# Kernel tuning notes

Hardware: AMD Instinct MI355X
Metric: run time of the kernel (lower is better)

## Reference

```python
"""Hybrid diffusion / flow-matching backbone layer over latent tokens (one trunk layer).

Two parallel token mixers (multi-head latent attention with low-rank KV and a
decoupled 2-D rotary key; differential attention with a learned lambda) read the
same adaLN-modulated input through ONE combined input projection. Each branch
has a Mamba-style SiLU gate path, is projected to D_MODEL, the two branches are
merged with per-channel sigmoid gates (Griffin-style), then one output
projection. Post-LayerNorm with DeepNorm residual scaling. Context tokens form
an un-noised prefix through the same weights (modulated by c_ctx, reading only
context); latent queries attend in one softmax to all latent + all context keys.

Inputs:  x (BATCH, SEQ, D_MODEL), c (BATCH, D_MODEL), ctx (BATCH, CTX_LEN, D_MODEL),
         c_ctx (D_MODEL,), plus per-layer weights stacked along a leading DEPTH axis.
Output:  latent stream (BATCH, SEQ, D_MODEL).
"""
import math
import jax, jax.numpy as jnp
from jax import lax
import numpy as np

D_MODEL = 1024
BATCH = 8
SEQ = 8192
DEPTH = 1

CTX_LEN = 256
GRID_W = 64
ROPE_THETA = 10000.0
Q_BLOCK = 128
LN_EPS = 1e-5
RMS_EPS = 1e-6
SUBLN_EPS = 1e-5

MLA_HEADS = 8
MLA_NOPE = 64
MLA_ROPE = 32
MLA_V = 64
MLA_Q_LORA = 384
MLA_KV_LORA = 256
MLA_WIDTH = MLA_HEADS * MLA_V
MLA_SCALE = (MLA_NOPE + MLA_ROPE) ** -0.5

DIFF_HEADS = 4
DIFF_HD = 64
DIFF_WIDTH = DIFF_HEADS * 2 * DIFF_HD
DIFF_SCALE = DIFF_HD ** -0.5

IN_SPLITS = (
    MLA_Q_LORA,
    MLA_KV_LORA,
    MLA_ROPE,
    MLA_WIDTH,
    DIFF_WIDTH,
    DIFF_WIDTH,
    DIFF_WIDTH,
    DIFF_WIDTH,
    2 * D_MODEL,
)
N_IN = sum(IN_SPLITS)
IN_OFFSETS = tuple(int(o) for o in np.cumsum(IN_SPLITS)[:-1])

ALPHA = (2 * DEPTH) ** 0.25
BETA = (8 * DEPTH) ** -0.25


def _rms_norm(x, w, eps):
    x32 = x.astype(jnp.float32)
    y = x32 * lax.rsqrt(jnp.mean(x32 * x32, axis=-1, keepdims=True) + eps)
    return y.astype(x.dtype) * w


def _layer_norm(x, g, b):
    x32 = x.astype(jnp.float32)
    mu = jnp.mean(x32, axis=-1, keepdims=True)
    var = jnp.mean(jnp.square(x32 - mu), axis=-1, keepdims=True)
    return ((x32 - mu) * lax.rsqrt(var + LN_EPS)).astype(x.dtype) * g + b


def _rope_1d(x, pos):
    half = x.shape[-1] // 2
    inv = ROPE_THETA ** (-jnp.arange(half, dtype=jnp.float32) / half)
    ang = pos[:, None] * inv[None, :]
    cos = jnp.cos(ang).astype(x.dtype)
    sin = jnp.sin(ang).astype(x.dtype)
    x1, x2 = x[..., :half], x[..., half:]
    return jnp.concatenate([x1 * cos - x2 * sin, x1 * sin + x2 * cos], axis=-1)


def _rope_2d(x, row, col):
    half = x.shape[-1] // 2
    return jnp.concatenate([_rope_1d(x[..., :half], row), _rope_1d(x[..., half:], col)], axis=-1)


def _blockwise(fn, qs):
    b, h, s, _ = qs[0].shape
    blocks = tuple(q.reshape(b, h, s // Q_BLOCK, Q_BLOCK, q.shape[-1]).transpose(2, 0, 1, 3, 4) for q in qs)
    out = lax.map(lambda qb: fn(*qb), blocks)
    n = out.shape[0]
    return out.transpose(1, 2, 0, 3, 4).reshape(b, h, n * Q_BLOCK, out.shape[-1])


def _softmax_attend(q, k, v, scale):
    s = jnp.einsum('bhqd,bhkd->bhqk', q, k).astype(jnp.float32) * scale
    p = jax.nn.softmax(s, axis=-1).astype(v.dtype)
    return jnp.einsum('bhqk,bhkd->bhqd', p, v)


def _diff_attend(q1, q2, k1, k2, v, lam, scale):
    s1 = jnp.einsum('bhqd,bhkd->bhqk', q1, k1).astype(jnp.float32) * scale
    s2 = jnp.einsum('bhqd,bhkd->bhqk', q2, k2).astype(jnp.float32) * scale
    p = jax.nn.softmax(s1, axis=-1) - lam * jax.nn.softmax(s2, axis=-1)
    return jnp.einsum('bhqk,bhkd->bhqd', p.astype(v.dtype), v)


def _branch_inputs(p, q_norm, kv_norm, w_uq, w_ukv, row, col):
    """Per-group transforms on the combined projection p (B, S, N_IN).
    row/col None -> context tokens (no position)."""
    c_q, c_kv, k_r, gate_a, dq, dk, dv, gate_d, merge = jnp.split(p, IN_OFFSETS, axis=-1)
    b, s, _ = p.shape
    q = jnp.einsum('bsr,rhd->bhsd', _rms_norm(c_q, q_norm, RMS_EPS),
                   w_uq.reshape(MLA_Q_LORA, MLA_HEADS, MLA_NOPE + MLA_ROPE))
    kv = jnp.einsum('bsr,rhd->bhsd', _rms_norm(c_kv, kv_norm, RMS_EPS),
                    w_ukv.reshape(MLA_KV_LORA, MLA_HEADS, MLA_NOPE + MLA_V))
    q_nope, q_rope = q[..., :MLA_NOPE], q[..., MLA_NOPE:]
    k_nope, v_mla = kv[..., :MLA_NOPE], kv[..., MLA_NOPE:]
    k_r = k_r[:, None]
    dq = dq.reshape(b, s, DIFF_HEADS, 2, DIFF_HD).transpose(0, 2, 3, 1, 4)
    dk = dk.reshape(b, s, DIFF_HEADS, 2, DIFF_HD).transpose(0, 2, 3, 1, 4)
    dv = dv.reshape(b, s, DIFF_HEADS, 2 * DIFF_HD).transpose(0, 2, 1, 3)
    if row is not None:
        q_rope = _rope_2d(q_rope, row, col)
        k_r = _rope_2d(k_r, row, col)
        dq = _rope_2d(dq, row, col)
        dk = _rope_2d(dk, row, col)
    q_mla = jnp.concatenate([q_nope, q_rope], axis=-1)
    k_mla = jnp.concatenate([k_nope, jnp.broadcast_to(k_r, k_nope.shape[:-1] + (MLA_ROPE,))], axis=-1)
    return (q_mla, k_mla, v_mla, dq, dk, dv), (gate_a, gate_d, merge)


def _mix(q_mla, k_mla, v_mla, dq, dk, dv, gates, lam, lam_init, diff_subln, w_oa, w_ob, w_out):
    gate_a, gate_d, merge = gates
    b, s = gate_a.shape[0], gate_a.shape[1]
    o_a = _blockwise(lambda q: _softmax_attend(q, k_mla, v_mla, MLA_SCALE), (q_mla,))
    k1, k2 = dk[:, :, 0], dk[:, :, 1]
    o_d = _blockwise(lambda q1, q2: _diff_attend(q1, q2, k1, k2, dv, lam, DIFF_SCALE),
                     (dq[:, :, 0], dq[:, :, 1]))
    o_d = _rms_norm(o_d, diff_subln, SUBLN_EPS) * (1.0 - lam_init)
    o_a = o_a.transpose(0, 2, 1, 3).reshape(b, s, MLA_WIDTH)
    o_d = o_d.transpose(0, 2, 1, 3).reshape(b, s, DIFF_WIDTH)
    y_a = (o_a * jax.nn.silu(gate_a)) @ w_oa
    y_d = (o_d * jax.nn.silu(gate_d)) @ w_ob
    m_a, m_d = merge[..., :D_MODEL], merge[..., D_MODEL:]
    return (jax.nn.sigmoid(m_a) * y_a + jax.nn.sigmoid(m_d) * y_d) @ w_out


def setup_inputs(seed: int = 0) -> dict:
    key = jax.random.key(seed)
    ks = jax.random.split(key, 20)
    nrm = lambda k, shape, s: jax.random.normal(k, shape, jnp.float32) * s
    L, D = DEPTH, D_MODEL
    return {
        "x": nrm(ks[0], (BATCH, SEQ, D), 1.0),
        "c": nrm(ks[1], (BATCH, D), 1.0),
        "ctx": nrm(ks[2], (BATCH, CTX_LEN, D), 1.0),
        "c_ctx": nrm(ks[3], (D,), 1.0),
        "w_mod": nrm(ks[4], (L, D, 3 * D), 0.5 * D ** -0.5),
        "b_mod": nrm(ks[5], (L, 3 * D), 0.01),
        "w_in": nrm(ks[6], (L, D, N_IN), D ** -0.5),
        "mla_q_norm": 1.0 + nrm(ks[7], (L, MLA_Q_LORA), 0.01),
        "mla_kv_norm": 1.0 + nrm(ks[8], (L, MLA_KV_LORA), 0.01),
        "w_uq": nrm(ks[9], (L, MLA_Q_LORA, MLA_HEADS * (MLA_NOPE + MLA_ROPE)), MLA_Q_LORA ** -0.5),
        "w_ukv": nrm(ks[10], (L, MLA_KV_LORA, MLA_HEADS * (MLA_NOPE + MLA_V)), MLA_KV_LORA ** -0.5),
        "diff_lambda": nrm(ks[11], (L, 4, DIFF_HD), 0.1),
        "diff_subln": 1.0 + nrm(ks[12], (L, 2 * DIFF_HD), 0.01),
        "w_oa": nrm(ks[13], (L, MLA_WIDTH, D), BETA * MLA_WIDTH ** -0.5),
        "w_ob": nrm(ks[14], (L, DIFF_WIDTH, D), BETA * DIFF_WIDTH ** -0.5),
        "w_out": nrm(ks[15], (L, D, D), BETA * D ** -0.5),
        "ln_g": 1.0 + nrm(ks[16], (L, D), 0.01),
        "ln_b": nrm(ks[17], (L, D), 0.01),
    }


def reference(x, c, ctx, c_ctx, w_mod, b_mod, w_in, mla_q_norm, mla_kv_norm, w_uq, w_ukv,
              diff_lambda, diff_subln, w_oa, w_ob, w_out, ln_g, ln_b):
    n = x.shape[1]
    ROWS = n // GRID_W
    row = jnp.broadcast_to(jnp.arange(ROWS, dtype=jnp.float32)[:, None], (ROWS, GRID_W)).reshape(-1)
    col = jnp.broadcast_to(jnp.arange(GRID_W, dtype=jnp.float32)[None, :], (ROWS, GRID_W)).reshape(-1)
    for l in range(DEPTH):
        shift, scale, gate = jnp.split(jax.nn.silu(c) @ w_mod[l] + b_mod[l], 3, axis=-1)
        shift_c, scale_c, gate_c = jnp.split(jax.nn.silu(c_ctx) @ w_mod[l] + b_mod[l], 3, axis=-1)
        h = x * (1.0 + scale[:, None]) + shift[:, None]
        h_c = ctx * (1.0 + scale_c) + shift_c
        lat_t, lat_g = _branch_inputs(h @ w_in[l], mla_q_norm[l], mla_kv_norm[l], w_uq[l], w_ukv[l], row, col)
        ctx_t, ctx_g = _branch_inputs(h_c @ w_in[l], mla_q_norm[l], mla_kv_norm[l], w_uq[l], w_ukv[l], None, None)
        lam_init = 0.8 - 0.6 * math.exp(-0.3 * l)
        lq1, lk1, lq2, lk2 = diff_lambda[l, 0], diff_lambda[l, 1], diff_lambda[l, 2], diff_lambda[l, 3]
        lam = (jnp.exp(jnp.sum(lq1 * lk1).astype(jnp.float32))
               - jnp.exp(jnp.sum(lq2 * lk2).astype(jnp.float32)) + lam_init)
        q_mla, k_mla, v_mla, dq, dk, dv = lat_t
        q_mla_c, k_mla_c, v_mla_c, dq_c, dk_c, dv_c = ctx_t
        k_all = jnp.concatenate([k_mla_c, k_mla], axis=2)
        v_all = jnp.concatenate([v_mla_c, v_mla], axis=2)
        dk_all = jnp.concatenate([dk_c, dk], axis=3)
        dv_all = jnp.concatenate([dv_c, dv], axis=2)
        y = _mix(q_mla, k_all, v_all, dq, dk_all, dv_all, lat_g, lam, lam_init,
                 diff_subln[l], w_oa[l], w_ob[l], w_out[l])
        if l + 1 < DEPTH:
            y_c = _mix(q_mla_c, k_mla_c, v_mla_c, dq_c, dk_c, dv_c, ctx_g, lam, lam_init,
                       diff_subln[l], w_oa[l], w_ob[l], w_out[l])
            ctx = _layer_norm(ALPHA * ctx + gate_c * y_c, ln_g[l], ln_b[l])
        x = _layer_norm(ALPHA * x + gate[:, None] * y, ln_g[l], ln_b[l])
    return x
```

## Files before the change

kernel.hip:

```cpp
#include <hip/hip_runtime.h>
#include <hip/hip_cooperative_groups.h>
#include <cstdio>
#include <cstdint>
namespace cg = cooperative_groups;
__device__ __forceinline__ int opq(int v) { asm volatile("" : "+v"(v)); return v; }
__device__ __forceinline__ int lane_id_v() { int l; asm volatile("v_mbcnt_lo_u32_b32 %0, -1, 0\n\tv_mbcnt_hi_u32_b32 %0, -1, %0" : "=v"(l)); return l; }
__device__ __forceinline__ float shflx(float v, int mask) { return __builtin_bit_cast(float, __builtin_amdgcn_ds_bpermute((lane_id_v() ^ mask) << 2, __builtin_bit_cast(int, v))); }
__device__ __forceinline__ float shfli(float v, int idx4) { return __builtin_bit_cast(float, __builtin_amdgcn_ds_bpermute(idx4, __builtin_bit_cast(int, v))); }
namespace pg8 {
#define PG8_LAS __attribute__((address_space(3)))
typedef unsigned short bf16_t;
typedef short bf16x8 __attribute__((ext_vector_type(8)));
typedef float f32x4 __attribute__((ext_vector_type(4)));
typedef unsigned u32x4 __attribute__((ext_vector_type(4)));
constexpr int BM = 256, BK = 64, HALF = 128, HTB = HALF * BK * 2  , STAGE_BYTES = 8 * HTB, NXCD = 8, WGM = 8;

__host__ __device__ __forceinline__ int lds_byte(int r, int c) { const int st = (r >> 4) * 2 + (c >> 5), rr = r & 15, cc = c & 31, ob = rr * 64 + cc * 2; return st * 1024 + (ob ^ (((ob >> 9) & 1) << 5)); }
__host__ __device__ __forceinline__ void stage_rc(int b, int& R, int& C) { const int st = b / 1024, sb = b % 1024, swz = sb ^ (((sb >> 9) & 1) << 5); R = (st >> 1) * 16 + swz / 64; C = (st & 1) * 32 + (swz % 64) / 2; }
__host__ __device__ __forceinline__ int perm32(int rho) { const int n = rho >> 4, i = rho & 15; return 8 * (i >> 2) + 4 * n + (i & 3); }

struct Unit { int pm, pn; };
struct Gemm { const bf16_t* A; const bf16_t* Bt; int M, N, K; };

struct StaticOrder {
    int nM, nN, nwg, G, c;
    __host__ __device__ void init(int M, int N, int G_, int c_) { nM = M / BM; nN = N / BM; nwg = nM * nN; G = G_; c = c_; }
    __host__ __device__ bool next(int i, Unit& u) const {
        const long L = (long)i * G + c; if (L >= nwg) return false;
        int wgid = (int)L; { const int q = nwg / NXCD, r = nwg % NXCD, xcd = wgid % NXCD, off = wgid / NXCD; wgid = (xcd < r ? xcd * (q + 1) : r * (q + 1) + (xcd - r) * q) + off; }
        const int nig = WGM * nN, gid = wgid / nig, fm = gid * WGM, gsz = (nM - fm) < WGM ? (nM - fm) : WGM;
        u.pm = fm + ((wgid % nig) % gsz); u.pn = (wgid % nig) / gsz; return true;
    }
    __device__ __forceinline__ void a_ready(const Unit&) const {}
    __device__ __forceinline__ void done(const Unit&) const {}
};

template <class Epi, class Sched, bool ALIGN_EPI = false, bool SP2 = false>
__device__ __forceinline__ void gemm_phase(PG8_LAS unsigned char* lds, const Gemm g, const Sched& S, const Epi& E, const int wid  ) {
    const int lane = lane_id_v(), tid = wid * 64 + lane, wr = wid >> 2, wc = wid & 3, fr = lane & 15, fq = lane >> 4;
    const int K = g.K, nt = K / BK;
    unsigned voffA[2], voffB[2];
#pragma unroll
    for (int i = 0; i < 2; ++i) { int R, C; stage_rc(tid * 16 + i * 8192, R, C); const int Rb = Epi::PERM ? ((R & ~31) + perm32(R & 31)) : R;
        voffA[i] = (unsigned)(R * K + C) * 2u; voffB[i] = (unsigned)(Rb * K + C) * 2u; }
    const size_t kstep = (size_t)(BK * 2);
    const size_t hstep = (size_t)HALF * K * 2;
    const size_t tstep = 2 * hstep;
    const unsigned ldsw = (unsigned)wid * 1024u;
    const int aoff = lds_byte(wr * 64 + fr, fq * 8), boff = lds_byte(wc * 32 + fr, fq * 8);
#define PG8_SA(b, h) (((b) * 2 + (h)) * HTB)
#define PG8_SB(b, h) ((4 + (b) * 2 + (h)) * HTB)
#define PG8_STAGE(bufoff, gbase, voff) do { _Pragma("unroll") for (int _i = 0; _i < 2; ++_i) \
        __builtin_amdgcn_global_load_lds((const unsigned*)((const char*)(gbase) + (voff)[_i]), (PG8_LAS unsigned*)(lds + (bufoff) + ldsw + _i * 8192), 16, 0, 0); } while (0)
#define PG8_LDA(dst, b, h) do { _Pragma("unroll") for (int m = 0; m < 4; ++m) _Pragma("unroll") for (int k = 0; k < 2; ++k) dst[m][k] = *(const PG8_LAS bf16x8*)(lds + PG8_SA(b, h) + aoff + m * 2048 + k * 1024); } while (0)
#define PG8_LDB(dst, b, h) do { _Pragma("unroll") for (int n = 0; n < 2; ++n) _Pragma("unroll") for (int k = 0; k < 2; ++k) dst[n][k] = *(const PG8_LAS bf16x8*)(lds + PG8_SB(b, h) + boff + n * 2048 + k * 1024); } while (0)
#define PG8_MMA(ai, bj, At, Bt) do { __builtin_amdgcn_s_setprio(1); _Pragma("unroll") for (int m = 0; m < 4; ++m) _Pragma("unroll") for (int n = 0; n < 2; ++n) _Pragma("unroll") for (int k = 0; k < 2; ++k) \
        acc[ai][bj][m][n] = __builtin_amdgcn_mfma_f32_16x16x32_bf16(Bt[n][k], At[m][k], acc[ai][bj][m][n], 0, 0, 0); __builtin_amdgcn_s_setprio(0); } while (0)
#define PG8_WAIT_V(n) asm volatile("s_waitcnt vmcnt(" #n ")" ::: "memory")
#define PG8_WAIT_L(n) asm volatile("s_waitcnt lgkmcnt(" #n ")" ::: "memory")
#define PG8_BAR __builtin_amdgcn_s_barrier()
#define PG8_SCHED __builtin_amdgcn_sched_barrier(0)
    Unit cur, nxt; int ui = 0;
    if (!S.next(0, cur)) return;
    f32x4 acc[2][2][4][2];
#pragma unroll
    for (int a = 0; a < 2; ++a)
#pragma unroll
        for (int b = 0; b < 2; ++b)
#pragma unroll
            for (int m = 0; m < 4; ++m)
#pragma unroll
                for (int n = 0; n < 2; ++n) acc[a][b][m][n] = (f32x4){0.f, 0.f, 0.f, 0.f};
    bf16x8 At[4][2], B0[2][2], B1[2][2];
    const char* cA = (const char*)g.A + (size_t)cur.pm * tstep; const char* cB = (const char*)g.Bt + (size_t)cur.pn * tstep;
    S.a_ready(cur);
    if constexpr (SP2) {
        PG8_STAGE(PG8_SB(0, 0), cB, voffB); PG8_STAGE(PG8_SB(0, 1), cB + hstep, voffB); PG8_STAGE(PG8_SA(0, 0), cA, voffA); PG8_STAGE(PG8_SA(0, 1), cA + hstep, voffA);
        if (wr == 1) PG8_BAR;
        PG8_WAIT_V(2); PG8_BAR;
        PG8_STAGE(PG8_SB(1, 0), cB + kstep, voffB); PG8_STAGE(PG8_SA(1, 0), cA + kstep, voffA); PG8_STAGE(PG8_SB(1, 1), cB + hstep + kstep, voffB);
        PG8_WAIT_V(6); PG8_BAR;
    } else {
        PG8_STAGE(PG8_SB(0, 0), cB, voffB); PG8_STAGE(PG8_SA(0, 0), cA, voffA); PG8_STAGE(PG8_SB(0, 1), cB + hstep, voffB); PG8_STAGE(PG8_SA(0, 1), cA + hstep, voffA);
        if (wr == 1) PG8_BAR;
        PG8_WAIT_V(4); PG8_BAR;
        PG8_STAGE(PG8_SB(1, 0), cB + kstep, voffB); PG8_STAGE(PG8_SA(1, 0), cA + kstep, voffA); PG8_STAGE(PG8_SB(1, 1), cB + hstep + kstep, voffB);
        PG8_WAIT_V(6); PG8_BAR;
    }
    for (;;) {
        const bool has_next = S.next(ui + 1, nxt);
        const char* nA = has_next ? (const char*)g.A + (size_t)nxt.pm * tstep : cA; const char* nB = has_next ? (const char*)g.Bt + (size_t)nxt.pn * tstep : cB;
        for (int t = 0; t < nt; t += 2) {
            const bool last = (t == nt - 2);
            const char* a1 = cA + (size_t)(t + 1) * kstep;
            const char* a2 = last ? nA : cA + (size_t)(t + 2) * kstep; const char* b2 = last ? nB : cB + (size_t)(t + 2) * kstep;
            const char* a3 = a2 + kstep; const char* b3 = b2 + kstep;
            if (last && has_next) S.a_ready(nxt);
            if constexpr (SP2) {
            PG8_LDB(B0, 0, 0); PG8_LDB(B1, 0, 1); PG8_SCHED; PG8_LDA(At, 0, 0); PG8_STAGE(PG8_SA(1, 1), a1 + hstep, voffA);
            PG8_WAIT_V(8); PG8_WAIT_L(0); PG8_BAR; PG8_MMA(0, 0, At, B0); PG8_MMA(0, 1, At, B1); PG8_BAR; PG8_SCHED;
            PG8_LDA(At, 0, 1); PG8_STAGE(PG8_SB(0, 0), b2, voffB); PG8_STAGE(PG8_SB(0, 1), b2 + hstep, voffB); PG8_STAGE(PG8_SA(0, 0), a2, voffA);
            PG8_WAIT_V(8); PG8_WAIT_L(0); PG8_BAR; PG8_MMA(1, 0, At, B0); PG8_MMA(1, 1, At, B1); PG8_BAR; PG8_SCHED;
            PG8_LDB(B0, 1, 0); PG8_LDB(B1, 1, 1); PG8_SCHED; PG8_LDA(At, 1, 0); PG8_STAGE(PG8_SA(0, 1), a2 + hstep, voffA);
            PG8_WAIT_V(8); PG8_WAIT_L(0); PG8_BAR; PG8_MMA(0, 0, At, B0); PG8_MMA(0, 1, At, B1); PG8_BAR; PG8_SCHED;
            PG8_LDA(At, 1, 1); PG8_STAGE(PG8_SB(1, 0), b3, voffB); PG8_STAGE(PG8_SB(1, 1), b3 + hstep, voffB); PG8_STAGE(PG8_SA(1, 0), a3, voffA);
            PG8_WAIT_V(8); PG8_WAIT_L(0); PG8_BAR; PG8_MMA(1, 0, At, B0); PG8_MMA(1, 1, At, B1); PG8_BAR; PG8_SCHED;
            } else {
            PG8_LDB(B0, 0, 0); PG8_SCHED; PG8_LDA(At, 0, 0); PG8_STAGE(PG8_SA(1, 1), a1 + hstep, voffA);
            PG8_WAIT_L(8); PG8_BAR; PG8_WAIT_L(0); PG8_MMA(0, 0, At, B0); PG8_BAR; PG8_SCHED;
            PG8_LDB(B1, 0, 1); PG8_STAGE(PG8_SB(0, 0), b2, voffB);
            PG8_BAR; PG8_WAIT_L(0); PG8_MMA(0, 1, At, B1); PG8_BAR;
            PG8_LDA(At, 0, 1); PG8_STAGE(PG8_SA(0, 0), a2, voffA);
            PG8_BAR; PG8_WAIT_L(0); PG8_MMA(1, 0, At, B0); PG8_BAR; PG8_SCHED;
            PG8_STAGE(PG8_SB(0, 1), b2 + hstep, voffB);
            PG8_WAIT_V(6); PG8_BAR; PG8_MMA(1, 1, At, B1); PG8_BAR;
            PG8_LDB(B0, 1, 0); PG8_SCHED; PG8_LDA(At, 1, 0); PG8_STAGE(PG8_SA(0, 1), a2 + hstep, voffA);
            PG8_WAIT_L(8); PG8_BAR; PG8_WAIT_L(0); PG8_MMA(0, 0, At, B0); PG8_BAR; PG8_SCHED;
            PG8_LDB(B1, 1, 1); PG8_STAGE(PG8_SB(1, 0), b3, voffB);
            PG8_BAR; PG8_WAIT_L(0); PG8_MMA(0, 1, At, B1); PG8_BAR;
            PG8_LDA(At, 1, 1); PG8_STAGE(PG8_SA(1, 0), a3, voffA);
            PG8_BAR; PG8_WAIT_L(0); PG8_MMA(1, 0, At, B0); PG8_BAR; PG8_SCHED;
            PG8_STAGE(PG8_SB(1, 1), b3 + hstep, voffB);
            PG8_WAIT_V(6); PG8_BAR; PG8_MMA(1, 1, At, B1); PG8_BAR;
            }
        }
        if constexpr (ALIGN_EPI) { if (wr == 0) PG8_BAR; }
        if constexpr (!Epi::AFTER_DRAIN) { E(acc, cur, wr, wc, fr, fq); S.done(cur); }
        if (!has_next) break;
#pragma unroll
        for (int a = 0; a < 2; ++a)
#pragma unroll
            for (int b = 0; b < 2; ++b)
#pragma unroll
                for (int m = 0; m < 4; ++m)
#pragma unroll
                    for (int n = 0; n < 2; ++n) acc[a][b][m][n] = (f32x4){0.f, 0.f, 0.f, 0.f};
        cur = nxt; cA = nA; cB = nB; ++ui;
        if constexpr (ALIGN_EPI) { if (wr == 1) PG8_BAR; }
    }
    PG8_WAIT_V(0);
    if constexpr (!ALIGN_EPI) { if (wr == 0) PG8_BAR; }
    PG8_BAR;
    if constexpr (Epi::AFTER_DRAIN) { E.fused(acc, cur, wr, wc, fr, fq, lds, wid, lane); S.done(cur); }
#undef PG8_SA
#undef PG8_SB
#undef PG8_STAGE
#undef PG8_LDA
#undef PG8_LDB
#undef PG8_MMA
#undef PG8_WAIT_V
#undef PG8_WAIT_L
#undef PG8_BAR
#undef PG8_SCHED
}
}
constexpr int DM = 1024, NB = 8, SEQ = 8192, CTX = 256, SKV = SEQ + CTX;
constexpr int MLAT = NB * SEQ, MALL = MLAT + NB * CTX;
constexpr int NINP = 5376;
typedef unsigned short bf16_t;
typedef short bf16x8 __attribute__((ext_vector_type(8)));
typedef short s16x4 __attribute__((ext_vector_type(4)));
typedef float f32x16 __attribute__((ext_vector_type(16)));
typedef float f32x4 __attribute__((ext_vector_type(4)));
typedef unsigned u32x4 __attribute__((ext_vector_type(4)));
typedef unsigned u32x2 __attribute__((ext_vector_type(2)));
#define LAS __attribute__((address_space(3)))
#define SBAR() __builtin_amdgcn_sched_barrier(0)
__device__ __forceinline__ unsigned cvtpk(float lo, float hi) { unsigned r; asm volatile("v_cvt_pk_bf16_f32 %0, %1, %2" : "=v"(r) : "v"(lo), "v"(hi)); return r; }
__device__ __forceinline__ unsigned f2bf(float f) { unsigned u = __builtin_bit_cast(unsigned, f); return (u + 0x7fffu + ((u >> 16) & 1u)) >> 16; }
__device__ __forceinline__ float bf2f(unsigned short b) { return __builtin_bit_cast(float, (unsigned)b << 16); }
__device__ __forceinline__ float bflo(unsigned w) { return __builtin_bit_cast(float, w << 16); }
__device__ __forceinline__ float bfhi(unsigned w) { return __builtin_bit_cast(float, w & 0xffff0000u); }
__device__ __forceinline__ float sigmoidf_(float v) { return 1.f / (1.f + __expf(-v)); }
__device__ __forceinline__ float wave_sum(float v) {
#pragma unroll
    for (int o = 1; o < 64; o <<= 1) v += shflx(v, o);
    return v;
}

namespace att {
template <bool MLA> struct Cfg {
    static constexpr int DQK = MLA ? 96 : 64, DV = MLA ? 64 : 128, NQ = DQK / 16, NCB = DV / 32;
    static constexpr int KROWB = MLA ? 256 : 128;
    static constexpr int LDQ = MLA ? 768 : 512, LDK = MLA ? 768 : 512, LDV = 512;
    static constexpr int SHM_V = 64 * DV * 2, SHM_K = 64 * KROWB;
};
constexpr float THR = 8.f;
__device__ __forceinline__ int crow(int r, int hi) { return (r & 3) + 8 * (r >> 2) + 4 * hi; }
template <bool MLA> __device__ __forceinline__ int kswz(int row, int colB) {
    if constexpr (MLA) return row * 256 + (colB ^ ((row & 15) << 4));
    else return row * 128 + (colB ^ (((row >> 1) & 7) << 4));
}
__device__ __forceinline__ float max3f(float a, float b, float c) { float r; asm("v_max3_f32 %0, %1, %2, %3" : "=v"(r) : "v"(a), "v"(b), "v"(c)); return r; }
template <bool FIRST> __device__ __forceinline__ void partialSM(f32x16& p0, f32x16& p1, float& m2, f32x16& negm, float& alpha) {
    constexpr float THR2 = THR * 1.4426950408889634f;
    float pmax = max3f(p0[0], p0[1], p0[2]);
#pragma unroll
    for (int r = 3; r < 15; r += 2) pmax = max3f(pmax, p0[r], p0[r + 1]);
    pmax = max3f(pmax, p0[15], p1[0]);
#pragma unroll
    for (int r = 1; r < 15; r += 2) pmax = max3f(pmax, p1[r], p1[r + 1]);
    pmax = fmaxf(pmax, p1[15]);
    { auto rr = __builtin_amdgcn_permlane32_swap(__float_as_uint(pmax), __float_as_uint(pmax), false, false);
      pmax = fmaxf(__uint_as_float(rr[0]), __uint_as_float(rr[1])); }
    if (!FIRST && __builtin_expect(__all(pmax <= THR2), 1)) { alpha = 1.f; }
    else {
        const float delta = FIRST ? pmax : fmaxf(pmax, 0.f);
        alpha = FIRST ? 1.f : __builtin_amdgcn_exp2f(-delta);
        m2 += delta;
#pragma unroll
        for (int r = 0; r < 16; ++r) { p0[r] -= delta; p1[r] -= delta; }
        const float nm = -m2;
#pragma unroll
        for (int r = 0; r < 16; ++r) negm[r] = nm;
    }
#pragma unroll
    for (int r = 0; r < 16; ++r) p0[r] = __builtin_amdgcn_exp2f(p0[r]);
}
__device__ __forceinline__ void finishSM(f32x16& p0, f32x16& p1, bf16x8& pa0, bf16x8& pa1, bf16x8& pa2, bf16x8& pa3) {
#pragma unroll
    for (int r = 0; r < 16; ++r) p1[r] = __builtin_amdgcn_exp2f(p1[r]);
#define PK4(P, BASE, OUT) do { unsigned a0 = cvtpk(P[BASE + 0], P[BASE + 1]), a1 = cvtpk(P[BASE + 2], P[BASE + 3]);   \
    unsigned b0 = cvtpk(P[BASE + 4], P[BASE + 5]), b1 = cvtpk(P[BASE + 6], P[BASE + 7]);                              \
    auto r0 = __builtin_amdgcn_permlane32_swap(a0, b0, false, false); auto r1 = __builtin_amdgcn_permlane32_swap(a1, b1, false, false); \
    u32x4 w = {r0[0], r1[0], r0[1], r1[1]}; OUT = *reinterpret_cast<bf16x8*>(&w); } while (0)
    PK4(p0, 0, pa0); PK4(p0, 8, pa1); PK4(p1, 0, pa2); PK4(p1, 8, pa3);
#undef PK4
}
template <bool MLA> __device__ __forceinline__ void qkt(f32x16& p0, f32x16& p1, const char* Ks, const bf16x8* qr, const f32x16& negm, int r32, int hi) {
    p0 = negm; p1 = negm;
#pragma unroll
    for (int d0 = 0; d0 < Cfg<MLA>::NQ; ++d0) { int cb = (d0 * 16 + hi * 8) * 2;
        bf16x8 b0 = *reinterpret_cast<const bf16x8*>(Ks + kswz<MLA>(r32, cb));
        bf16x8 b1 = *reinterpret_cast<const bf16x8*>(Ks + kswz<MLA>(32 + r32, cb));
        p0 = __builtin_amdgcn_mfma_f32_32x32x16_bf16(b0, qr[d0], p0, 0, 0, 0);
        p1 = __builtin_amdgcn_mfma_f32_32x32x16_bf16(b1, qr[d0], p1, 0, 0, 0); }
}
template <int NCB> __device__ __forceinline__ int v_st(int k, int c) { const int kk = (k & ~0xC) | ((k & 4) << 1) | ((k & 8) >> 1); return ((kk >> 3) * NCB + (c >> 5)) * 512 + ((kk & 7) * 32 + (c & 31)) * 2; }
__device__ __forceinline__ int v_rd_base(int lane) { return ((lane & 3) << 3) | (((lane >> 2) & 3) << 6) | (((lane >> 4) & 1) << 5) | (((lane >> 5) & 1) << 8); }
template <int NCB> constexpr int v_rd_off(int d0, int ks, int half) { return d0 * 512 + (ks * 2 + half) * NCB * 512; }
template <int OFF> __device__ __forceinline__ s16x4 tr_read(int vb) {
    s16x4 r; asm volatile("ds_read_b64_tr_b16 %0, %1 offset:%2" : "=&v"(r) : "v"(vb), "i"(OFF) : "memory"); return r;
}
template <int NCB, int D0> __device__ __forceinline__ void pv_one(f32x16& od, int vb, bf16x8 pa0, bf16x8 pa1, bf16x8 pa2, bf16x8 pa3) {
    const s16x4 l0 = tr_read<v_rd_off<NCB>(D0, 0, 0)>(vb), h0 = tr_read<v_rd_off<NCB>(D0, 0, 1)>(vb), l1 = tr_read<v_rd_off<NCB>(D0, 1, 0)>(vb), h1 = tr_read<v_rd_off<NCB>(D0, 1, 1)>(vb);
    const s16x4 l2 = tr_read<v_rd_off<NCB>(D0, 2, 0)>(vb), h2 = tr_read<v_rd_off<NCB>(D0, 2, 1)>(vb), l3 = tr_read<v_rd_off<NCB>(D0, 3, 0)>(vb), h3 = tr_read<v_rd_off<NCB>(D0, 3, 1)>(vb);
    asm volatile("s_waitcnt lgkmcnt(0)" ::: "memory"); SBAR();
#define PK(L, H) (bf16x8){L[0], L[1], L[2], L[3], H[0], H[1], H[2], H[3]}
    od = __builtin_amdgcn_mfma_f32_32x32x16_bf16(pa0, PK(l0, h0), od, 0, 0, 0);
    od = __builtin_amdgcn_mfma_f32_32x32x16_bf16(pa1, PK(l1, h1), od, 0, 0, 0);
    od = __builtin_amdgcn_mfma_f32_32x32x16_bf16(pa2, PK(l2, h2), od, 0, 0, 0);
    od = __builtin_amdgcn_mfma_f32_32x32x16_bf16(pa3, PK(l3, h3), od, 0, 0, 0);
#undef PK
}
template <int NCB> __device__ __forceinline__ void pv_all(f32x16* o, f32x16& ol, int vb, bf16x8 pa0, bf16x8 pa1, bf16x8 pa2, bf16x8 pa3) {
    { const short one = (short)0x3F80; const bf16x8 ones = {one, one, one, one, one, one, one, one};
      ol = __builtin_amdgcn_mfma_f32_32x32x16_bf16(pa0, ones, ol, 0, 0, 0); ol = __builtin_amdgcn_mfma_f32_32x32x16_bf16(pa1, ones, ol, 0, 0, 0);
      ol = __builtin_amdgcn_mfma_f32_32x32x16_bf16(pa2, ones, ol, 0, 0, 0); ol = __builtin_amdgcn_mfma_f32_32x32x16_bf16(pa3, ones, ol, 0, 0, 0); }
    pv_one<NCB, 0>(o[0], vb, pa0, pa1, pa2, pa3); pv_one<NCB, 1>(o[1], vb, pa0, pa1, pa2, pa3);
    if constexpr (NCB == 4) { pv_one<NCB, 2>(o[2], vb, pa0, pa1, pa2, pa3); pv_one<NCB, 3>(o[3], vb, pa0, pa1, pa2, pa3); }
}

template <bool MLA>
__device__ __forceinline__ void attn_core(const bf16_t* __restrict__ Qb, const bf16_t* __restrict__ Kh, const bf16_t* __restrict__ Vh, int seq, char* lds,
                                          f32x16 (&o)[Cfg<MLA>::NCB], const int wid  ) {
    using CF = Cfg<MLA>;
    constexpr int NQ = CF::NQ, NCB = CF::NCB, SHM_V = CF::SHM_V, SHM_K = CF::SHM_K, LDQ = CF::LDQ, LDK = CF::LDK, LDV = CF::LDV;
    const int lane = lane_id_v(), tid = wid * 64 + lane, r32 = lane & 31, hi = lane >> 5;
    char* V_lds = lds; char* K_lds = lds + 2 * SHM_V;
    float* wsp = (float*)(lds + 2 * SHM_V + 2 * SHM_K) + wid * 64; float* al_l = wsp + 32;
    float m2 = 0.f; f32x16 negm = f32x16{}, ol = f32x16{}; bf16x8 qr[NQ];
#pragma unroll
    for (int d = 0; d < NCB; ++d) o[d] = f32x16{};
    const bf16_t* Qw = Qb + (long)(wid * 32 + r32) * LDQ + hi * 8;
#pragma unroll
    for (int d0 = 0; d0 < NQ; ++d0) qr[d0] = *reinterpret_cast<const bf16x8*>(Qw + d0 * 16);
    const int vr0 = MLA ? (tid >> 3) : (tid >> 4), vc0 = MLA ? (tid & 7) * 8 : (tid & 15) * 8;
    const int vst0 = v_st<NCB>(vr0, vc0), vst1 = v_st<NCB>(32 + vr0, vc0);
    const int kcA = MLA ? tid : tid, krA = MLA ? (kcA / 12) : (tid >> 3), kcolA = MLA ? (kcA % 12) * 8 : (tid & 7) * 8;
    const int kcB = 512 + (tid & 255), krB = kcB / 12, kcolB = (kcB % 12) * 8;
    const int kstA = kswz<MLA>(krA, kcolA * 2), kstB = kswz<MLA>(krB, kcolB * 2);
    const int vb0 = (int)(uintptr_t)V_lds + v_rd_base(lane);
    struct { bf16x8 a, b, c; } sr_[2];
#define SLOAD(i, k0) do { if constexpr (MLA) { \
        sr_[i].a = *reinterpret_cast<const bf16x8*>(&Vh[(long)((k0) + vr0) * LDV + vc0]); \
        sr_[i].b = *reinterpret_cast<const bf16x8*>(&Kh[(long)((k0) + krA) * LDK + kcolA]); \
        sr_[i].c = *reinterpret_cast<const bf16x8*>(&Kh[(long)((k0) + krB) * LDK + kcolB]); \
    } else { \
        sr_[i].a = *reinterpret_cast<const bf16x8*>(&Vh[(long)((k0) + vr0) * LDV + vc0]); \
        sr_[i].b = *reinterpret_cast<const bf16x8*>(&Vh[(long)((k0) + 32 + vr0) * LDV + vc0]); \
        sr_[i].c = *reinterpret_cast<const bf16x8*>(&Kh[(long)((k0) + krA) * LDK + kcolA]); } } while (0)
#define SWRITE(bf, i) do { if constexpr (MLA) { \
        *(bf16x8*)(V_lds + (bf) * SHM_V + vst0) = sr_[i].a; \
        *(bf16x8*)(K_lds + (bf) * SHM_K + kstA) = sr_[i].b; \
        if (tid < 256) *(bf16x8*)(K_lds + (bf) * SHM_K + kstB) = sr_[i].c; \
    } else { \
        *(bf16x8*)(V_lds + (bf) * SHM_V + vst0) = sr_[i].a; \
        *(bf16x8*)(V_lds + (bf) * SHM_V + vst1) = sr_[i].b; \
        *(bf16x8*)(K_lds + (bf) * SHM_K + kstA) = sr_[i].c; } } while (0)
#define SWAIT() asm volatile("s_waitcnt vmcnt(3)" ::: "memory")
#define RESC(a) do { if (__any((a) < 1.f)) { if (hi == 0) al_l[r32] = (a); asm volatile("s_waitcnt lgkmcnt(0)" ::: "memory"); \
    _Pragma("unroll") for (int r = 0; r < 16; ++r) { const float al_ = al_l[crow(r, hi)]; ol[r] *= al_; _Pragma("unroll") for (int d = 0; d < NCB; ++d) o[d][r] *= al_; } } } while (0)
    f32x16 pA0, pA1, pB0, pB1; float alA, alB; bf16x8 pa0, pa1, pa2, pa3; const int NT = seq / 64;
    constexpr int SE = 0, SO = 1;
    SLOAD(SE, 0); asm volatile("s_waitcnt vmcnt(0)" ::: "memory"); SWRITE(0, SE); __syncthreads();
    qkt<MLA>(pA0, pA1, K_lds, qr, negm, r32, hi); partialSM<true>(pA0, pA1, m2, negm, alA);
    SLOAD(SO, 64); if (2 < NT) SLOAD(SE, 2 * 64);
    SWAIT(); SWRITE(1, SO); __syncthreads();
    for (int j = 1; j + 1 < NT; j += 2) {
        SBAR(); qkt<MLA>(pB0, pB1, K_lds + SHM_K, qr, negm, r32, hi);
        finishSM(pA0, pA1, pa0, pa1, pa2, pa3); SBAR();
        SLOAD(SO, (j + 2) * 64); SBAR();
        pv_all<NCB>(o, ol, vb0, pa0, pa1, pa2, pa3); partialSM<false>(pB0, pB1, m2, negm, alB);
        __syncthreads(); SWAIT(); SWRITE(0, SE);
        RESC(alB); __syncthreads();
        SBAR(); qkt<MLA>(pA0, pA1, K_lds, qr, negm, r32, hi);
        finishSM(pB0, pB1, pa0, pa1, pa2, pa3); SBAR();
        if (j + 3 < NT) SLOAD(SE, (j + 3) * 64); SBAR();
        pv_all<NCB>(o, ol, vb0 + SHM_V, pa0, pa1, pa2, pa3); partialSM<false>(pA0, pA1, m2, negm, alA);
        __syncthreads(); SWAIT(); SWRITE(1, SO);
        RESC(alA); __syncthreads();
    }
    SBAR(); qkt<MLA>(pB0, pB1, K_lds + SHM_K, qr, negm, r32, hi);
    finishSM(pA0, pA1, pa0, pa1, pa2, pa3); SBAR();
    pv_all<NCB>(o, ol, vb0, pa0, pa1, pa2, pa3); partialSM<false>(pB0, pB1, m2, negm, alB);
    __syncthreads(); RESC(alB);
    finishSM(pB0, pB1, pa0, pa1, pa2, pa3); SBAR();
    pv_all<NCB>(o, ol, vb0 + SHM_V, pa0, pa1, pa2, pa3);
#pragma unroll
    for (int r = 0; r < 16; ++r) { const float rl = __builtin_amdgcn_rcpf(ol[r]);
#pragma unroll
        for (int d = 0; d < NCB; ++d) o[d][r] *= rl; }
#undef SLOAD
#undef SWRITE
#undef SWAIT
#undef RESC
}
}
typedef float2 cs_t;
__device__ __forceinline__ void store8(bf16_t* p, f32x4 v0, f32x4 v1) {
    u32x4 w; w.x = cvtpk(v0[0], v0[1]); w.y = cvtpk(v0[2], v0[3]); w.z = cvtpk(v1[0], v1[1]); w.w = cvtpk(v1[2], v1[3]);
    *(u32x4*)p = w;
}
__device__ __forceinline__ float dot8(f32x4 v0, f32x4 v1) { return (v0[0] * v0[0] + v0[1] * v0[1]) + (v0[2] * v0[2] + v0[3] * v0[3]) + (v1[0] * v1[0] + v1[1] * v1[1]) + (v1[2] * v1[2] + v1[3] * v1[3]); }
__device__ __forceinline__ void rope64(f32x4& v0, f32x4& v1, const cs_t* __restrict__ CS16, int gr, int gc, int wc, int fq, bool apply) {
    f32x4 p0, p1; const int ix = (lane_id_v() ^ 32) << 2;
#pragma unroll
    for (int j = 0; j < 4; ++j) { p0[j] = shfli(v0[j], ix); p1[j] = shfli(v1[j], ix); }
    if (apply) {
        const int pos = (wc & 1) ? gc : gr; const cs_t* t = CS16 + pos * 16 + 8 * (fq & 1);
        const float sg = (fq < 2) ? -1.f : 1.f;
#pragma unroll
        for (int j = 0; j < 4; ++j) { const cs_t a = t[j], b = t[4 + j];
            v0[j] = v0[j] * a.x + sg * p0[j] * a.y; v1[j] = v1[j] * b.x + sg * p1[j] * b.y; }
    }
}
__device__ __forceinline__ void rope32(f32x4& v0, f32x4& v1, const cs_t* __restrict__ CS8, int gr, int gc, int g, bool apply) {
    f32x4 p0, p1; const int ix = (lane_id_v() ^ 16) << 2;
#pragma unroll
    for (int j = 0; j < 4; ++j) { p0[j] = shfli(v0[j], ix); p1[j] = shfli(v1[j], ix); }
    if (apply) {
        const int pos = (g >= 2) ? gc : gr; const cs_t* t = CS8 + pos * 8;
        const float sg = (g & 1) ? 1.f : -1.f;
#pragma unroll
        for (int j = 0; j < 4; ++j) { const cs_t a = t[j], b = t[4 + j];
            v0[j] = v0[j] * a.x + sg * p0[j] * a.y; v1[j] = v1[j] * b.x + sg * p1[j] * b.y; }
    }
}
#define EPI_ARGS const pg8::f32x4 (&acc)[2][2][4][2], const pg8::Unit& u, int wr, int wc, int fr, int fq
#define EPI_RECOMPUTE { const int l_ = lane_id_v(); fr = l_ & 15; fq = l_ >> 4; }

struct EpiP1 {
    static constexpr bool PERM = true, AFTER_DRAIN = false;
    bf16_t *CKV, *CQ, *KMLA, *GA, *DQ, *DK, *DV, *GD, *MG; float *SSKV, *SSQ; const cs_t *CS16, *CS8;
    __device__ __forceinline__ void operator()(EPI_ARGS) const {
        EPI_RECOMPUTE
        const int pm = u.pm, pn = u.pn; const bool lat = pm < 256;
        if (!lat && !(pn == 0 || pn == 2 || (pn >= 7 && pn <= 10))) return;
        const int row0 = pm * 256 + wr * 64 + fr;
        const int kv0 = (lat ? (pm >> 5) * SKV + CTX + (pm & 31) * 256 : (pm - 256) * SKV) + wr * 64 + fr;
        const int lcw = wc * 32 + 8 * fq;
#pragma unroll
        for (int ai = 0; ai < 2; ++ai)
#pragma unroll
            for (int m = 0; m < 4; ++m) {
                __builtin_amdgcn_sched_barrier(0); const int row = opq(row0 + ai * 128 + m * 16), kvrow = kv0 + (row - row0);
                const int s = row & (SEQ - 1), gr = s >> 6, gc = s & 63;
                float ssq = 0.f;
#pragma unroll
                for (int bj = 0; bj < 2; ++bj) {
                    f32x4 v0 = acc[ai][bj][m][0], v1 = acc[ai][bj][m][1]; const int lc = bj * 128 + lcw;
                    if (pn == 0) { ssq += dot8(v0, v1); store8(CKV + (size_t)kvrow * 256 + lc, v0, v1); }
                    else if (pn == 1) { ssq += dot8(v0, v1); store8(CQ + (size_t)row * 384 + lc, v0, v1); }
                    else if (pn == 2) {
                        if (bj == 0) { if (lat) { ssq += dot8(v0, v1); store8(CQ + (size_t)row * 384 + 256 + lc, v0, v1); } }
                        else if (wc == 0) { rope32(v0, v1, CS8, gr, gc, fq, lat);
#pragma unroll
                            for (int h = 0; h < 8; ++h) store8(KMLA + (size_t)kvrow * 768 + h * 96 + 64 + 8 * fq, v0, v1); }
                    }
                    else if (pn <= 4 || pn == 11 || pn == 12) {
#pragma unroll
                        for (int j = 0; j < 4; ++j) { v0[j] = v0[j] * sigmoidf_(v0[j]); v1[j] = v1[j] * sigmoidf_(v1[j]); }
                        bf16_t* dst = (pn <= 4) ? GA + (size_t)row * 512 + (pn - 3) * 256 + lc : GD + (size_t)row * 512 + (pn - 11) * 256 + lc;
                        store8(dst, v0, v1);
                    }
                    else if (pn <= 6) { v0 = v0 * 0.18033688011112042f; v1 = v1 * 0.18033688011112042f;
                        rope64(v0, v1, CS16, gr, gc, wc, fq, true); store8(DQ + (size_t)row * 512 + (pn - 5) * 256 + lc, v0, v1); }
                    else if (pn <= 8) { rope64(v0, v1, CS16, gr, gc, wc, fq, lat); store8(DK + (size_t)kvrow * 512 + (pn - 7) * 256 + lc, v0, v1); }
                    else if (pn <= 10) { store8(DV + (size_t)kvrow * 512 + (pn - 9) * 256 + lc, v0, v1); }
                    else {
#pragma unroll
                        for (int j = 0; j < 4; ++j) { v0[j] = sigmoidf_(v0[j]); v1[j] = sigmoidf_(v1[j]); }
                        store8(MG + (size_t)row * 2048 + (pn - 13) * 256 + lc, v0, v1);
                    }
                }
                if (pn <= 2) {
                    ssq += shflx(ssq, 16); ssq += shflx(ssq, 32);
                    if (fq == 0) { if (pn == 0) atomicAdd(SSKV + kvrow, ssq); else if (lat) atomicAdd(SSQ + row, ssq); }
                }
            }
    }
};
struct EpiQ {
    static constexpr bool PERM = true, AFTER_DRAIN = false;
    bf16_t* QMLA; const float* SSQ; const cs_t* CS8;
    __device__ __forceinline__ void operator()(EPI_ARGS) const {
        EPI_RECOMPUTE
        const int row0 = u.pm * 256 + wr * 64 + fr;
#pragma unroll
        for (int ai = 0; ai < 2; ++ai)
#pragma unroll
            for (int m = 0; m < 4; ++m) {
                __builtin_amdgcn_sched_barrier(0); const int row = opq(row0 + ai * 128 + m * 16); const int s = row & (SEQ - 1), gr = s >> 6, gc = s & 63;
                const float rs = 0.14724445f / sqrtf(SSQ[row] * (1.f / 384.f) + 1e-6f);
#pragma unroll
                for (int bj = 0; bj < 2; ++bj) {
                    f32x4 v0 = acc[ai][bj][m][0] * rs, v1 = acc[ai][bj][m][1] * rs;
                    const int c0 = u.pn * 256 + bj * 128 + wc * 32 + 8 * fq, d = c0 % 96;
                    rope32(v0, v1, CS8, gr, gc, (d - 64) >> 3, d >= 64);
                    store8(QMLA + (size_t)row * 768 + c0, v0, v1);
                }
            }
    }
};
struct EpiKV {
    static constexpr bool PERM = true, AFTER_DRAIN = false;
    bf16_t *KMLA, *VMLA; const float* SSKV;
    __device__ __forceinline__ void operator()(EPI_ARGS) const {
        EPI_RECOMPUTE
        const int row0 = u.pm * 256 + wr * 64 + fr;
#pragma unroll
        for (int ai = 0; ai < 2; ++ai)
#pragma unroll
            for (int m = 0; m < 4; ++m) {
                __builtin_amdgcn_sched_barrier(0); const int row = opq(row0 + ai * 128 + m * 16);
                const float rs = 1.f / sqrtf(SSKV[row] * (1.f / 256.f) + 1e-6f);
#pragma unroll
                for (int bj = 0; bj < 2; ++bj) {
                    const f32x4 v0 = acc[ai][bj][m][0] * rs, v1 = acc[ai][bj][m][1] * rs;
                    const int h = u.pn * 2 + bj, d = wc * 32 + 8 * fq;
                    if (wc < 2) store8(KMLA + (size_t)row * 768 + h * 96 + d, v0, v1);
                    else store8(VMLA + (size_t)row * 512 + h * 64 + (d - 64), v0, v1);
                }
            }
    }
};
template <bool ACCUM> struct EpiZ {
    static constexpr bool PERM = true, AFTER_DRAIN = false;
    bf16_t* Z; const bf16_t* MG;
    __device__ __forceinline__ void operator()(EPI_ARGS) const {
        EPI_RECOMPUTE
        const int row0 = u.pm * 256 + wr * 64 + fr;
#pragma unroll
        for (int ai = 0; ai < 2; ++ai)
#pragma unroll
            for (int m = 0; m < 4; ++m) {
                __builtin_amdgcn_sched_barrier(0); const int row = opq(row0 + ai * 128 + m * 16);
#pragma unroll
                for (int bj = 0; bj < 2; ++bj) {
                    f32x4 v0 = acc[ai][bj][m][0], v1 = acc[ai][bj][m][1];
                    const int c0 = u.pn * 256 + bj * 128 + wc * 32 + 8 * fq;
                    const u32x4 g = *(const u32x4*)(MG + (size_t)row * 2048 + c0);
                    v0[0] *= bflo(g.x); v0[1] *= bfhi(g.x); v0[2] *= bflo(g.y); v0[3] *= bfhi(g.y);
                    v1[0] *= bflo(g.z); v1[1] *= bfhi(g.z); v1[2] *= bflo(g.w); v1[3] *= bfhi(g.w);
                    bf16_t* zp = Z + (size_t)row * 1024 + c0;
                    if (ACCUM) { const u32x4 z = *(const u32x4*)zp;
                        v0[0] += bflo(z.x); v0[1] += bfhi(z.x); v0[2] += bflo(z.y); v0[3] += bfhi(z.y);
                        v1[0] += bflo(z.z); v1[1] += bfhi(z.z); v1[2] += bflo(z.w); v1[3] += bfhi(z.w); }
                    store8(zp, v0, v1);
                }
            }
    }
};
struct EpiOut {
    static constexpr bool PERM = true, AFTER_DRAIN = false;
    float* OUT; const float* X; const float* MOD;
    __device__ __forceinline__ void operator()(EPI_ARGS) const {
        EPI_RECOMPUTE
        const int row0 = u.pm * 256 + wr * 64 + fr; const float ALPHA = 1.189207115002721f;
        const float* gate = MOD + (size_t)(u.pm >> 5) * 3072 + 2048;
#pragma unroll
        for (int ai = 0; ai < 2; ++ai)
#pragma unroll
            for (int m = 0; m < 4; ++m) {
                __builtin_amdgcn_sched_barrier(0); const int row = opq(row0 + ai * 128 + m * 16);
#pragma unroll
                for (int bj = 0; bj < 2; ++bj) {
                    const int c0 = u.pn * 256 + bj * 128 + wc * 32 + 8 * fq;
                    const f32x4 x0 = *(const f32x4*)(X + (size_t)row * 1024 + c0), x1 = *(const f32x4*)(X + (size_t)row * 1024 + c0 + 4);
                    const f32x4 g0 = *(const f32x4*)(gate + c0), g1 = *(const f32x4*)(gate + c0 + 4);
                    *(f32x4*)(OUT + (size_t)row * 1024 + c0) = x0 * ALPHA + g0 * acc[ai][bj][m][0];
                    *(f32x4*)(OUT + (size_t)row * 1024 + c0 + 4) = x1 * ALPHA + g1 * acc[ai][bj][m][1];
                }
            }
    }
};
constexpr size_t MiB = 1u << 20;
constexpr size_t WS_SSKV = 0, WS_SSQ = 512 * 1024, CTL_ZERO_BYTES = 1 * MiB;
constexpr size_t WS_MOD = 1 * MiB, WS_CS16 = 1 * MiB + 128 * 1024, WS_CS8 = 1 * MiB + 192 * 1024;
constexpr size_t WS_WIN = 2 * MiB, WS_WUQ = 13 * MiB, WS_WUKV = 14 * MiB, WS_WOA = 15 * MiB, WS_WOB = 16 * MiB, WS_WOUT = 17 * MiB;
constexpr size_t WS_HBF = 32 * MiB;
constexpr size_t WS_VMLA = WS_HBF, WS_Z = WS_HBF;
constexpr size_t WS_KMLA = 164 * MiB;
constexpr size_t WS_GA = 263 * MiB;
constexpr size_t WS_DQ = 327 * MiB;
constexpr size_t WS_DK = 391 * MiB;
constexpr size_t WS_DV = 457 * MiB;
constexpr size_t WS_GD = 523 * MiB;
constexpr size_t WS_MG = 587 * MiB;
constexpr size_t WS_QMLA = 843 * MiB;
constexpr size_t WS_END = 939 * MiB;
constexpr size_t OUT_CKV = 0, OUT_CQ = 33 * MiB;
constexpr int LDS_BYTES = 131072;

struct Args {
    const float *x, *c, *ctx, *c_ctx, *w_mod, *b_mod, *w_in, *q_norm, *kv_norm, *w_uq, *w_ukv, *dlam, *subln, *w_oa, *w_ob, *w_out, *ln_g, *ln_b;
    float* out; unsigned char* ws;
};

__device__ __forceinline__ void tr_item(const float* __restrict__ W, int K, int N, int srcn0, const float* __restrict__ ksc, bf16_t* WT, int dstn0, int k0, float* scr, int lane) {
#pragma unroll 8
    for (int i = 0; i < 32; ++i) { const int kk = 2 * i + (lane >> 5);
        float v = 0.f; if (srcn0 >= 0) { v = W[(size_t)(k0 + kk) * N + srcn0 + (lane & 31)]; if (ksc) v *= ksc[k0 + kk]; }
        scr[kk * 33 + (lane & 31)] = v; }
    asm volatile("s_waitcnt lgkmcnt(0)" ::: "memory");
    const int c = lane & 7;
#pragma unroll
    for (int j = 0; j < 4; ++j) { const int n = (lane >> 3) + 8 * j; const float* s = scr + (8 * c) * 33 + n;
        u32x4 o; o.x = cvtpk(s[0 * 33], s[1 * 33]); o.y = cvtpk(s[2 * 33], s[3 * 33]); o.z = cvtpk(s[4 * 33], s[5 * 33]); o.w = cvtpk(s[6 * 33], s[7 * 33]);
        *(u32x4*)(WT + (size_t)(dstn0 + n) * K + k0 + 8 * c) = o; }
    asm volatile("s_waitcnt lgkmcnt(0)" ::: "memory");
}

__global__ void __launch_bounds__(512, 2) fwd_mega(Args a) {
    extern __shared__ __attribute__((aligned(16))) unsigned char lds[];
    cg::grid_group grid = cg::this_grid();
    const int wave = __builtin_amdgcn_readfirstlane((int)threadIdx.x >> 6);
#define LANE_TID const int lane = lane_id_v(), tid = wave * 64 + lane; (void)tid; (void)lane;
    const int G = gridDim.x, bid = blockIdx.x;
    const int gw = bid * 8 + wave, NGW = G * 8;
    unsigned char* ws = a.ws; unsigned char* ob = (unsigned char*)a.out;
    float* SSKV = (float*)(ws + WS_SSKV); float* SSQ = (float*)(ws + WS_SSQ); float* MOD = (float*)(ws + WS_MOD);
    cs_t* CS16 = (cs_t*)(ws + WS_CS16); cs_t* CS8 = (cs_t*)(ws + WS_CS8);
    bf16_t* WIN = (bf16_t*)(ws + WS_WIN); bf16_t* WUQ = (bf16_t*)(ws + WS_WUQ); bf16_t* WUKV = (bf16_t*)(ws + WS_WUKV);
    bf16_t* WOA = (bf16_t*)(ws + WS_WOA); bf16_t* WOB = (bf16_t*)(ws + WS_WOB); bf16_t* WOUT = (bf16_t*)(ws + WS_WOUT);
    bf16_t* HBF = (bf16_t*)(ws + WS_HBF); bf16_t* VMLA = (bf16_t*)(ws + WS_VMLA); bf16_t* Z = (bf16_t*)(ws + WS_Z);
    bf16_t* KMLA = (bf16_t*)(ws + WS_KMLA); bf16_t* GA = (bf16_t*)(ws + WS_GA); bf16_t* DQ = (bf16_t*)(ws + WS_DQ); bf16_t* DK = (bf16_t*)(ws + WS_DK);
    bf16_t* DV = (bf16_t*)(ws + WS_DV); bf16_t* GD = (bf16_t*)(ws + WS_GD); bf16_t* MG = (bf16_t*)(ws + WS_MG); bf16_t* QMLA = (bf16_t*)(ws + WS_QMLA);
    bf16_t* CKV = (bf16_t*)(ob + OUT_CKV); bf16_t* CQ = (bf16_t*)(ob + OUT_CQ);
    PG8_LAS unsigned char* ldsp = (PG8_LAS unsigned char*)lds;

#ifndef PHMASK
#define PHMASK 0xfff
#endif
    if (PHMASK & (1 << 0)) {
        LANE_TID
        float* A = (float*)lds; float* red = (float*)(lds + 36864);
        for (int cb = bid; cb < 96; cb += G) {
            __syncthreads();
            for (int i = tid; i < 9 * 1024; i += 512) { const int r = i >> 10, k = i & 1023; const float v = r < 8 ? a.c[r * 1024 + k] : a.c_ctx[k]; A[i] = v * sigmoidf_(v); }
            __syncthreads();
            const int cl = tid & 31, col = cb * 32 + cl, kq = tid >> 5;
            float acc[9];
#pragma unroll
            for (int r = 0; r < 9; ++r) acc[r] = 0.f;
#pragma unroll 4
            for (int kk = 0; kk < 64; ++kk) { const int k = kq * 64 + kk; const float w = a.w_mod[(size_t)k * 3072 + col];
#pragma unroll
                for (int r = 0; r < 9; ++r) acc[r] += A[r * 1024 + k] * w; }
#pragma unroll
            for (int r = 0; r < 9; ++r) red[(kq * 9 + r) * 32 + cl] = acc[r];
            __syncthreads();
            if (tid < 288) { const int r = tid >> 5; float s = 0.f;
                for (int q = 0; q < 16; ++q) s += red[(q * 9 + r) * 32 + cl];
                MOD[r * 3072 + col] = s + a.b_mod[col]; }
        }
        __syncthreads();
        float* scr = (float*)lds + wave * (64 * 33);
        constexpr int I_IN = 16 * 168, I_UQ = 6 * 24, I_UKV = 4 * 32, I_OA = 8 * 32, I_OB = 8 * 32, I_OUT = 16 * 32;
        constexpr int NITEMS = I_IN + I_UQ + I_UKV + I_OA + I_OB + I_OUT;
        for (int it = gw; it < NITEMS; it += NGW) {
            int r = it;
            if (r < I_IN) { const int kb = r / 168, nb = r % 168, d0 = nb * 32;
                const int s0 = d0 < 256 ? 384 + d0 : d0 < 640 ? d0 - 256 : d0 < 672 ? d0 : d0 < 768 ? -1 : d0 - 96;
                tr_item(a.w_in, 1024, 5280, s0, nullptr, WIN, d0, kb * 64, scr, lane); continue; } r -= I_IN;
            if (r < I_UQ) { tr_item(a.w_uq, 384, 768, (r % 24) * 32, a.q_norm, WUQ, (r % 24) * 32, (r / 24) * 64, scr, lane); continue; } r -= I_UQ;
            if (r < I_UKV) { tr_item(a.w_ukv, 256, 1024, (r % 32) * 32, a.kv_norm, WUKV, (r % 32) * 32, (r / 32) * 64, scr, lane); continue; } r -= I_UKV;
            if (r < I_OA) { tr_item(a.w_oa, 512, 1024, (r % 32) * 32, nullptr, WOA, (r % 32) * 32, (r / 32) * 64, scr, lane); continue; } r -= I_OA;
            if (r < I_OB) { tr_item(a.w_ob, 512, 1024, (r % 32) * 32, nullptr, WOB, (r % 32) * 32, (r / 32) * 64, scr, lane); continue; } r -= I_OB;
            tr_item(a.w_out, 1024, 1024, (r % 32) * 32, nullptr, WOUT, (r % 32) * 32, (r / 32) * 64, scr, lane);
        }
        if (bid == G - 1) {
            for (int i = tid; i < 128 * 16; i += 512) { const int pos = i >> 4, f = i & 15; const float inv = powf(10000.f, -(float)f / 16.f), ang = (float)pos * inv; CS16[i] = make_float2(cosf(ang), sinf(ang)); }
            for (int i = tid; i < 128 * 8; i += 512) { const int pos = i >> 3, f = i & 7; const float inv = powf(10000.f, -(float)f / 8.f), ang = (float)pos * inv; CS8[i] = make_float2(cosf(ang), sinf(ang)); }
        }
    }
    grid.sync();

    if (PHMASK & (1 << 1)) for (int m = gw; m < MALL; m += NGW) {
        LANE_TID
        const float* src; const float* mod;
        if (m < MLAT) { src = a.x + (size_t)m * 1024; mod = MOD + (size_t)(m >> 13) * 3072; } else { src = a.ctx + (size_t)(m - MLAT) * 1024; mod = MOD + 8 * 3072; }
#pragma unroll
        for (int j = 0; j < 4; ++j) { const int c4 = lane + 64 * j;
            const f32x4 v = ((const f32x4*)src)[c4], sh = ((const f32x4*)mod)[c4], sc = ((const f32x4*)(mod + 1024))[c4];
            const f32x4 h = v * (sc + 1.f) + sh; u32x2 w; w.x = cvtpk(h[0], h[1]); w.y = cvtpk(h[2], h[3]);
            *(u32x2*)(HBF + (size_t)m * 1024 + c4 * 4) = w; }
    }
    grid.sync();

    if (PHMASK & (1 << 2)) {
        pg8::Gemm g{HBF, WIN, MALL, NINP, 1024}; pg8::StaticOrder S; S.init(MALL, NINP, G, bid);
        EpiP1 E{CKV, CQ, KMLA, GA, DQ, DK, DV, GD, MG, SSKV, SSQ, CS16, CS8};
        pg8::gemm_phase<EpiP1, pg8::StaticOrder, true, true>(ldsp, g, S, E, wave);
    }
    grid.sync();

    if (PHMASK & (1 << 3)) {
        pg8::Gemm g{CQ, WUQ, MLAT, 768, 384}; pg8::StaticOrder S; S.init(MLAT, 768, G, bid);
        EpiQ E{QMLA, SSQ, CS8};
        pg8::gemm_phase<EpiQ, pg8::StaticOrder, true, true>(ldsp, g, S, E, wave);
    }
    if (PHMASK & (1 << 4)) {
        pg8::Gemm g{CKV, WUKV, MALL, 1024, 256}; pg8::StaticOrder S; S.init(MALL, 1024, G, bid);
        EpiKV E{KMLA, VMLA, SSKV};
        pg8::gemm_phase<EpiKV, pg8::StaticOrder, true, true>(ldsp, g, S, E, wave);
    }
    grid.sync();

    if (PHMASK & (3 << 5)) {
        float lam;
        { LANE_TID
        { const float s1 = wave_sum(a.dlam[lane] * a.dlam[64 + lane]), s2 = wave_sum(a.dlam[128 + lane] * a.dlam[192 + lane]); lam = __builtin_bit_cast(float, __builtin_amdgcn_readfirstlane(__builtin_bit_cast(int, __expf(s1) - __expf(s2) + 0.2f))); } }
        const bool xcd_order = (G == 256);
        const int nrounds = xcd_order ? 12 : (NB * 12 * 32 + G - 1) / G;
        for (int rd = 0; rd < nrounds; ++rd) {
            int b, hs, qb;
            if (xcd_order) { b = bid & 7; qb = bid >> 3; hs = rd; }
            else { const int idx = rd * G + bid; if (idx >= NB * 12 * 32) break; b = idx / (12 * 32); hs = (idx / 32) % 12; qb = idx % 32; }
            const size_t qrow0 = (size_t)b * SEQ + qb * 256, krow0 = (size_t)b * SKV;
            __syncthreads();
            LANE_TID
            const int r32 = lane & 31, hi = lane >> 5;
            if (hs < 8) { if (PHMASK & (1 << 5)) {
                f32x16 o[2];
                att::attn_core<true>(QMLA + qrow0 * 768 + hs * 96, KMLA + krow0 * 768 + hs * 96, VMLA + krow0 * 512 + hs * 64, SKV, (char*)lds, o, wave);
                char* T = (char*)lds + 51200 + wave * 8192; char* tw = T + hi * 512 + r32 * 2;
#pragma unroll
                for (int r = 0; r < 16; ++r)
#pragma unroll
                    for (int d0 = 0; d0 < 2; ++d0) *(bf16_t*)(tw + ((r & 3) + 8 * (r >> 2)) * 128 + d0 * 64) = (bf16_t)cvtpk(o[d0][r], o[d0][r]);
#pragma unroll
                for (int j = 0; j < 4; ++j) { const int id = j * 64 + lane, row = id >> 3, c8 = id & 7;
                    const u32x4 t = *(const u32x4*)(T + id * 16);
                    bf16_t* gp = GA + (qrow0 + wave * 32 + row) * 512 + hs * 64 + c8 * 8; const u32x4 g = *(const u32x4*)gp;
                    u32x4 w; w.x = cvtpk(bflo(t.x) * bflo(g.x), bfhi(t.x) * bfhi(g.x)); w.y = cvtpk(bflo(t.y) * bflo(g.y), bfhi(t.y) * bfhi(g.y));
                    w.z = cvtpk(bflo(t.z) * bflo(g.z), bfhi(t.z) * bfhi(g.z)); w.w = cvtpk(bflo(t.w) * bflo(g.w), bfhi(t.w) * bfhi(g.w));
                    *(u32x4*)gp = w; }
            } } else if (PHMASK & (1 << 6)) {
                const int h = hs - 8;
                unsigned* stash = (unsigned*)(lds + 51200 + wave * 8192) + lane;
                f32x16 o[4];
                att::attn_core<false>(DQ + qrow0 * 512 + h * 128, DK + krow0 * 512 + h * 128, DV + krow0 * 512 + h * 128, SKV, (char*)lds, o, wave);
#pragma unroll
                for (int d0 = 0; d0 < 4; ++d0)
#pragma unroll
                    for (int r = 0; r < 16; r += 2) stash[(d0 * 8 + (r >> 1)) * 64] = cvtpk(o[d0][r], o[d0][r + 1]);
                att::attn_core<false>(DQ + qrow0 * 512 + h * 128 + 64, DK + krow0 * 512 + h * 128 + 64, DV + krow0 * 512 + h * 128, SKV, (char*)lds, o, wave);
#pragma unroll
                for (int d0 = 0; d0 < 4; ++d0)
#pragma unroll
                    for (int r = 0; r < 16; r += 2) { const unsigned w = stash[(d0 * 8 + (r >> 1)) * 64];
                        o[d0][r] = bflo(w) - lam * o[d0][r]; o[d0][r + 1] = bfhi(w) - lam * o[d0][r + 1]; }
                asm volatile("s_waitcnt lgkmcnt(0)" ::: "memory"); SBAR();
                char* T = (char*)lds + 51200 + wave * 8192; char* tw = T + hi * 1024 + r32 * 2;
#pragma unroll
                for (int r = 0; r < 16; ++r)
#pragma unroll
                    for (int d0 = 0; d0 < 4; ++d0) *(bf16_t*)(tw + ((r & 3) + 8 * (r >> 2)) * 256 + d0 * 64) = (bf16_t)cvtpk(o[d0][r], o[d0][r]);
                const int c16 = lane & 15;
                const f32x4 sw0 = *(const f32x4*)(a.subln + c16 * 8), sw1 = *(const f32x4*)(a.subln + c16 * 8 + 4);
#pragma unroll
                for (int j = 0; j < 8; ++j) { const int id = j * 64 + lane, row = id >> 4;
                    const u32x4 t = *(const u32x4*)(T + id * 16);
                    float e[8] = {bflo(t.x), bfhi(t.x), bflo(t.y), bfhi(t.y), bflo(t.z), bfhi(t.z), bflo(t.w), bfhi(t.w)};
                    float ss = 0.f;
#pragma unroll
                    for (int k = 0; k < 8; ++k) ss += e[k] * e[k];
                    ss += shflx(ss, 1); ss += shflx(ss, 2); ss += shflx(ss, 4); ss += shflx(ss, 8);
                    const float rs = 0.8f / sqrtf(ss * (1.f / 128.f) + 1e-5f);
                    bf16_t* gp = GD + (qrow0 + wave * 32 + row) * 512 + h * 128 + c16 * 8; const u32x4 g = *(const u32x4*)gp;
                    u32x4 w; w.x = cvtpk(e[0] * rs * sw0[0] * bflo(g.x), e[1] * rs * sw0[1] * bfhi(g.x)); w.y = cvtpk(e[2] * rs * sw0[2] * bflo(g.y), e[3] * rs * sw0[3] * bfhi(g.y));
                    w.z = cvtpk(e[4] * rs * sw1[0] * bflo(g.z), e[5] * rs * sw1[1] * bfhi(g.z)); w.w = cvtpk(e[6] * rs * sw1[2] * bflo(g.w), e[7] * rs * sw1[3] * bfhi(g.w));
                    *(u32x4*)gp = w; }
            }
        }
    }
    grid.sync();

    if (PHMASK & (1 << 7)) {
        pg8::Gemm g{GA, WOA, MLAT, 1024, 512}; pg8::StaticOrder S; S.init(MLAT, 1024, G, bid);
        EpiZ<false> E{Z, MG};
        pg8::gemm_phase<EpiZ<false>, pg8::StaticOrder, true, true>(ldsp, g, S, E, wave);
    }
    if (PHMASK & (1 << 8)) {
        pg8::Gemm g{GD, WOB, MLAT, 1024, 512}; pg8::StaticOrder S; S.init(MLAT, 1024, G, bid);
        EpiZ<true> E{Z, MG + 1024};
        pg8::gemm_phase<EpiZ<true>, pg8::StaticOrder, true, true>(ldsp, g, S, E, wave);
    }
    grid.sync();

    if (PHMASK & (1 << 9)) {
        pg8::Gemm g{Z, WOUT, MLAT, 1024, 1024}; pg8::StaticOrder S; S.init(MLAT, 1024, G, bid);
        EpiOut E{a.out, a.x, MOD};
        pg8::gemm_phase<EpiOut, pg8::StaticOrder, true, true>(ldsp, g, S, E, wave);
    }
    grid.sync();

    if (PHMASK & (1 << 10)) for (int m = gw; m < MLAT; m += NGW) {
        LANE_TID
        f32x4* rowp = (f32x4*)(a.out + (size_t)m * 1024) + lane;
        f32x4 v[4]; float s = 0.f;
#pragma unroll
        for (int j = 0; j < 4; ++j) { v[j] = rowp[64 * j]; s += (v[j][0] + v[j][1]) + (v[j][2] + v[j][3]); }
        const float mean = wave_sum(s) * (1.f / 1024.f); float s2 = 0.f;
#pragma unroll
        for (int j = 0; j < 4; ++j) { v[j] = v[j] - mean; s2 += (v[j][0] * v[j][0] + v[j][1] * v[j][1]) + (v[j][2] * v[j][2] + v[j][3] * v[j][3]); }
        const float rstd = 1.f / sqrtf(wave_sum(s2) * (1.f / 1024.f) + 1e-5f);
#pragma unroll
        for (int j = 0; j < 4; ++j) { const f32x4 g = ((const f32x4*)a.ln_g)[lane + 64 * j], bb = ((const f32x4*)a.ln_b)[lane + 64 * j]; rowp[64 * j] = v[j] * rstd * g + bb; }
    }
}

extern "C" void kernel_launch(void* const* d_in, const int* in_sizes, int n_in, void* d_out, int out_size, void* d_ws, size_t ws_size, hipStream_t stream) {
    static int grid = 0;
    if (grid == 0) {
        if (n_in != 18 || in_sizes[0] != MLAT * DM || out_size != MLAT * DM || ws_size < WS_END) {
            fprintf(stderr, "kernel_launch: shape/workspace mismatch: n_in %d in0 %d out %d ws %zu (need %zu)\n", n_in, n_in > 0 ? in_sizes[0] : -1, out_size, ws_size, (size_t)WS_END); grid = -1; return; }
        int dev = 0, cus = 0, per_cu = 0;
        hipGetDevice(&dev); hipDeviceGetAttribute(&cus, hipDeviceAttributeMultiprocessorCount, dev);
        if (hipFuncSetAttribute((const void*)fwd_mega, hipFuncAttributeMaxDynamicSharedMemorySize, LDS_BYTES) != hipSuccess) { fprintf(stderr, "kernel_launch: hipFuncSetAttribute failed\n"); grid = -1; return; }
        if (hipOccupancyMaxActiveBlocksPerMultiprocessor(&per_cu, (const void*)fwd_mega, 512, LDS_BYTES) != hipSuccess || per_cu < 1) { fprintf(stderr, "kernel_launch: occupancy query gave %d\n", per_cu); per_cu = 1; }
        (void)hipGetLastError();
        grid = cus * 1;
    }
    if (grid < 0) return;
    hipMemsetAsync((char*)d_ws, 0, CTL_ZERO_BYTES, stream);
    Args a{};
    a.x = (const float*)d_in[0]; a.c = (const float*)d_in[1]; a.ctx = (const float*)d_in[2]; a.c_ctx = (const float*)d_in[3]; a.w_mod = (const float*)d_in[4]; a.b_mod = (const float*)d_in[5];
    a.w_in = (const float*)d_in[6]; a.q_norm = (const float*)d_in[7]; a.kv_norm = (const float*)d_in[8]; a.w_uq = (const float*)d_in[9]; a.w_ukv = (const float*)d_in[10];
    a.dlam = (const float*)d_in[11]; a.subln = (const float*)d_in[12]; a.w_oa = (const float*)d_in[13]; a.w_ob = (const float*)d_in[14]; a.w_out = (const float*)d_in[15];
    a.ln_g = (const float*)d_in[16]; a.ln_b = (const float*)d_in[17]; a.out = (float*)d_out; a.ws = (unsigned char*)d_ws;
    void* args[] = {&a};
    hipError_t e = hipLaunchCooperativeKernel((const void*)fwd_mega, dim3(grid), dim3(512), args, LDS_BYTES, stream);
    if (e != hipSuccess) fprintf(stderr, "kernel_launch: cooperative launch failed: %s (grid %d)\n", hipGetErrorString(e), grid);
}
```

Baseline: 5.731 ms.

## Restructure attention pipeline with deeper K/V buffering and register row sums

Reworks the attention inner loop to stage K in a 3-deep and V in a 4-deep LDS ring and to prefetch K and V fragments into registers before the MFMAs. The row-sum MFMA against a ones vector is replaced by summing the probabilities in registers. The change also adds SIMD-based wave grouping with a staggered barrier, rewrites the attention work distribution, sends the gated outputs to separate buffers, adds REP and PROBE debug macros, and drops the workspace memset. It is meant to overlap LDS traffic with matrix work and to cut redundant MFMA work. In exchange it uses more LDS and registers and carries probe scaffolding, and removing the memset risks stale control state.

```diff
diff --git a/kernel.hip b/kernel.hip
--- a/kernel.hip
+++ b/kernel.hip
@@ -166,12 +166,16 @@
 typedef unsigned u32x2 __attribute__((ext_vector_type(2)));
 #define LAS __attribute__((address_space(3)))
 #define SBAR() __builtin_amdgcn_sched_barrier(0)
-__device__ __forceinline__ unsigned cvtpk(float lo, float hi) { unsigned r; asm volatile("v_cvt_pk_bf16_f32 %0, %1, %2" : "=v"(r) : "v"(lo), "v"(hi)); return r; }
+typedef float f32x2_t __attribute__((ext_vector_type(2)));
+typedef __bf16 bf16x2_t __attribute__((ext_vector_type(2)));
+__device__ __forceinline__ unsigned cvtpk(float lo, float hi) { f32x2_t v = {lo, hi}; bf16x2_t b = __builtin_convertvector(v, bf16x2_t); return __builtin_bit_cast(unsigned, b); }
+__device__ __forceinline__ unsigned cvtpk_a(float lo, float hi) { unsigned r; asm volatile("v_cvt_pk_bf16_f32 %0, %1, %2" : "=v"(r) : "v"(lo), "v"(hi)); return r; }
 __device__ __forceinline__ unsigned f2bf(float f) { unsigned u = __builtin_bit_cast(unsigned, f); return (u + 0x7fffu + ((u >> 16) & 1u)) >> 16; }
 __device__ __forceinline__ float bf2f(unsigned short b) { return __builtin_bit_cast(float, (unsigned)b << 16); }
 __device__ __forceinline__ float bflo(unsigned w) { return __builtin_bit_cast(float, w << 16); }
 __device__ __forceinline__ float bfhi(unsigned w) { return __builtin_bit_cast(float, w & 0xffff0000u); }
 __device__ __forceinline__ float sigmoidf_(float v) { return 1.f / (1.f + __expf(-v)); }
+__device__ __forceinline__ float sigmoid_fast(float v) { return __builtin_amdgcn_rcpf(1.f + __builtin_amdgcn_exp2f(-1.4426950408889634f * v)); }
 __device__ __forceinline__ float wave_sum(float v) {
 #pragma unroll
     for (int o = 1; o < 64; o <<= 1) v += shflx(v, o);
@@ -179,6 +183,9 @@
 }
 
 namespace att {
+#ifndef PROBE_NOLOAD
+#define PROBE_NOLOAD 0
+#endif
 template <bool MLA> struct Cfg {
     static constexpr int DQK = MLA ? 96 : 64, DV = MLA ? 64 : 128, NQ = DQK / 16, NCB = DV / 32;
     static constexpr int KROWB = MLA ? 256 : 128;
@@ -192,7 +199,7 @@
     else return row * 128 + (colB ^ (((row >> 1) & 7) << 4));
 }
 __device__ __forceinline__ float max3f(float a, float b, float c) { float r; asm("v_max3_f32 %0, %1, %2, %3" : "=v"(r) : "v"(a), "v"(b), "v"(c)); return r; }
-template <bool FIRST> __device__ __forceinline__ void partialSM(f32x16& p0, f32x16& p1, float& m2, f32x16& negm, float& alpha) {
+__device__ __forceinline__ void rowmax_adjust(f32x16& p0, f32x16& p1, float& m2, f32x16& negm, float& alpha, const bool first) {
     constexpr float THR2 = THR * 1.4426950408889634f;
     float pmax = max3f(p0[0], p0[1], p0[2]);
 #pragma unroll
@@ -203,10 +210,10 @@
     pmax = fmaxf(pmax, p1[15]);
     { auto rr = __builtin_amdgcn_permlane32_swap(__float_as_uint(pmax), __float_as_uint(pmax), false, false);
       pmax = fmaxf(__uint_as_float(rr[0]), __uint_as_float(rr[1])); }
-    if (!FIRST && __builtin_expect(__all(pmax <= THR2), 1)) { alpha = 1.f; }
+    if (!first && __builtin_expect(__all(pmax <= THR2), 1)) { alpha = 1.f; }
     else {
-        const float delta = FIRST ? pmax : fmaxf(pmax, 0.f);
-        alpha = FIRST ? 1.f : __builtin_amdgcn_exp2f(-delta);
+        const float delta = first ? pmax : fmaxf(pmax, 0.f);
+        alpha = first ? 1.f : __builtin_amdgcn_exp2f(-delta);
         m2 += delta;
 #pragma unroll
         for (int r = 0; r < 16; ++r) { p0[r] -= delta; p1[r] -= delta; }
@@ -214,27 +221,40 @@
 #pragma unroll
         for (int r = 0; r < 16; ++r) negm[r] = nm;
     }
+}
+__device__ __forceinline__ float exp_pack(f32x16& p0, f32x16& p1, bf16x8& pa0, bf16x8& pa1, bf16x8& pa2, bf16x8& pa3) {
 #pragma unroll
     for (int r = 0; r < 16; ++r) p0[r] = __builtin_amdgcn_exp2f(p0[r]);
-}
-__device__ __forceinline__ void finishSM(f32x16& p0, f32x16& p1, bf16x8& pa0, bf16x8& pa1, bf16x8& pa2, bf16x8& pa3) {
 #pragma unroll
     for (int r = 0; r < 16; ++r) p1[r] = __builtin_amdgcn_exp2f(p1[r]);
-#define PK4(P, BASE, OUT) do { unsigned a0 = cvtpk(P[BASE + 0], P[BASE + 1]), a1 = cvtpk(P[BASE + 2], P[BASE + 3]);   \
-    unsigned b0 = cvtpk(P[BASE + 4], P[BASE + 5]), b1 = cvtpk(P[BASE + 6], P[BASE + 7]);                              \
+    SBAR(); asm volatile("s_nop 1" ::: "memory"); SBAR();
+#define PK4(P, BASE, OUT) do { unsigned a0 = cvtpk_a(P[BASE + 0], P[BASE + 1]), a1 = cvtpk_a(P[BASE + 2], P[BASE + 3]);   \
+    unsigned b0 = cvtpk_a(P[BASE + 4], P[BASE + 5]), b1 = cvtpk_a(P[BASE + 6], P[BASE + 7]);                              \
     auto r0 = __builtin_amdgcn_permlane32_swap(a0, b0, false, false); auto r1 = __builtin_amdgcn_permlane32_swap(a1, b1, false, false); \
     u32x4 w = {r0[0], r1[0], r0[1], r1[1]}; OUT = *reinterpret_cast<bf16x8*>(&w); } while (0)
     PK4(p0, 0, pa0); PK4(p0, 8, pa1); PK4(p1, 0, pa2); PK4(p1, 8, pa3);
 #undef PK4
+    float ps0 = 0.f, ps1 = 0.f;
+#pragma unroll
+    for (int r = 0; r < 16; ++r) { ps0 += p0[r]; ps1 += p1[r]; }
+    float ps = ps0 + ps1;
+    { auto rr = __builtin_amdgcn_permlane32_swap(__float_as_uint(ps), __float_as_uint(ps), false, false);
+      ps = __uint_as_float(rr[0]) + __uint_as_float(rr[1]); }
+    return ps;
 }
 template <bool MLA> __device__ __forceinline__ void qkt(f32x16& p0, f32x16& p1, const char* Ks, const bf16x8* qr, const f32x16& negm, int r32, int hi) {
+    constexpr int NQ = Cfg<MLA>::NQ;
+    bf16x8 kf[2 * NQ];
+#pragma unroll
+    for (int d0 = 0; d0 < NQ; ++d0) { const int cb = (d0 * 16 + hi * 8) * 2;
+        kf[2 * d0] = *reinterpret_cast<const bf16x8*>(Ks + kswz<MLA>(r32, cb));
+        kf[2 * d0 + 1] = *reinterpret_cast<const bf16x8*>(Ks + kswz<MLA>(32 + r32, cb)); }
+    SBAR();
     p0 = negm; p1 = negm;
 #pragma unroll
-    for (int d0 = 0; d0 < Cfg<MLA>::NQ; ++d0) { int cb = (d0 * 16 + hi * 8) * 2;
-        bf16x8 b0 = *reinterpret_cast<const bf16x8*>(Ks + kswz<MLA>(r32, cb));
-        bf16x8 b1 = *reinterpret_cast<const bf16x8*>(Ks + kswz<MLA>(32 + r32, cb));
-        p0 = __builtin_amdgcn_mfma_f32_32x32x16_bf16(b0, qr[d0], p0, 0, 0, 0);
-        p1 = __builtin_amdgcn_mfma_f32_32x32x16_bf16(b1, qr[d0], p1, 0, 0, 0); }
+    for (int d0 = 0; d0 < NQ; ++d0) {
+        p0 = __builtin_amdgcn_mfma_f32_32x32x16_bf16(kf[2 * d0], qr[d0], p0, 0, 0, 0);
+        p1 = __builtin_amdgcn_mfma_f32_32x32x16_bf16(kf[2 * d0 + 1], qr[d0], p1, 0, 0, 0); }
 }
 template <int NCB> __device__ __forceinline__ int v_st(int k, int c) { const int kk = (k & ~0xC) | ((k & 4) << 1) | ((k & 8) >> 1); return ((kk >> 3) * NCB + (c >> 5)) * 512 + ((kk & 7) * 32 + (c & 31)) * 2; }
 __device__ __forceinline__ int v_rd_base(int lane) { return ((lane & 3) << 3) | (((lane >> 2) & 3) << 6) | (((lane >> 4) & 1) << 5) | (((lane >> 5) & 1) << 8); }
@@ -253,23 +273,41 @@
     od = __builtin_amdgcn_mfma_f32_32x32x16_bf16(pa3, PK(l3, h3), od, 0, 0, 0);
 #undef PK
 }
-template <int NCB> __device__ __forceinline__ void pv_all(f32x16* o, f32x16& ol, int vb, bf16x8 pa0, bf16x8 pa1, bf16x8 pa2, bf16x8 pa3) {
-    { const short one = (short)0x3F80; const bf16x8 ones = {one, one, one, one, one, one, one, one};
-      ol = __builtin_amdgcn_mfma_f32_32x32x16_bf16(pa0, ones, ol, 0, 0, 0); ol = __builtin_amdgcn_mfma_f32_32x32x16_bf16(pa1, ones, ol, 0, 0, 0);
-      ol = __builtin_amdgcn_mfma_f32_32x32x16_bf16(pa2, ones, ol, 0, 0, 0); ol = __builtin_amdgcn_mfma_f32_32x32x16_bf16(pa3, ones, ol, 0, 0, 0); }
+template <int NCB> __device__ __forceinline__ void pv_all(f32x16* o, int vb, bf16x8 pa0, bf16x8 pa1, bf16x8 pa2, bf16x8 pa3) {
     pv_one<NCB, 0>(o[0], vb, pa0, pa1, pa2, pa3); pv_one<NCB, 1>(o[1], vb, pa0, pa1, pa2, pa3);
     if constexpr (NCB == 4) { pv_one<NCB, 2>(o[2], vb, pa0, pa1, pa2, pa3); pv_one<NCB, 3>(o[3], vb, pa0, pa1, pa2, pa3); }
 }
 
+template <int NCB, int D0> __device__ __forceinline__ void v_frag_read(s16x4 (&f)[8], int vb) {
+    f[0] = tr_read<v_rd_off<NCB>(D0, 0, 0)>(vb); f[1] = tr_read<v_rd_off<NCB>(D0, 0, 1)>(vb); f[2] = tr_read<v_rd_off<NCB>(D0, 1, 0)>(vb); f[3] = tr_read<v_rd_off<NCB>(D0, 1, 1)>(vb);
+    f[4] = tr_read<v_rd_off<NCB>(D0, 2, 0)>(vb); f[5] = tr_read<v_rd_off<NCB>(D0, 2, 1)>(vb); f[6] = tr_read<v_rd_off<NCB>(D0, 3, 0)>(vb); f[7] = tr_read<v_rd_off<NCB>(D0, 3, 1)>(vb);
+}
+__device__ __forceinline__ void pv_mma(f32x16& od, const s16x4 (&f)[8], bf16x8 pa0, bf16x8 pa1, bf16x8 pa2, bf16x8 pa3) {
+#define PK(L, H) (bf16x8){L[0], L[1], L[2], L[3], H[0], H[1], H[2], H[3]}
+    od = __builtin_amdgcn_mfma_f32_32x32x16_bf16(pa0, PK(f[0], f[1]), od, 0, 0, 0);
+    od = __builtin_amdgcn_mfma_f32_32x32x16_bf16(pa1, PK(f[2], f[3]), od, 0, 0, 0);
+    od = __builtin_amdgcn_mfma_f32_32x32x16_bf16(pa2, PK(f[4], f[5]), od, 0, 0, 0);
+    od = __builtin_amdgcn_mfma_f32_32x32x16_bf16(pa3, PK(f[6], f[7]), od, 0, 0, 0);
+#undef PK
+}
+__device__ __forceinline__ void pv_mma2(f32x16& oa, f32x16& ob, const s16x4 (&f)[8], const s16x4 (&h)[8], bf16x8 pa0, bf16x8 pa1, bf16x8 pa2, bf16x8 pa3) {
+#define PK(L, H) (bf16x8){L[0], L[1], L[2], L[3], H[0], H[1], H[2], H[3]}
+    oa = __builtin_amdgcn_mfma_f32_32x32x16_bf16(pa0, PK(f[0], f[1]), oa, 0, 0, 0); ob = __builtin_amdgcn_mfma_f32_32x32x16_bf16(pa0, PK(h[0], h[1]), ob, 0, 0, 0);
+    oa = __builtin_amdgcn_mfma_f32_32x32x16_bf16(pa1, PK(f[2], f[3]), oa, 0, 0, 0); ob = __builtin_amdgcn_mfma_f32_32x32x16_bf16(pa1, PK(h[2], h[3]), ob, 0, 0, 0);
+    oa = __builtin_amdgcn_mfma_f32_32x32x16_bf16(pa2, PK(f[4], f[5]), oa, 0, 0, 0); ob = __builtin_amdgcn_mfma_f32_32x32x16_bf16(pa2, PK(h[4], h[5]), ob, 0, 0, 0);
+    oa = __builtin_amdgcn_mfma_f32_32x32x16_bf16(pa3, PK(f[6], f[7]), oa, 0, 0, 0); ob = __builtin_amdgcn_mfma_f32_32x32x16_bf16(pa3, PK(h[6], h[7]), ob, 0, 0, 0);
+#undef PK
+}
+#define LWAIT0() do { asm volatile("s_waitcnt lgkmcnt(0)" ::: "memory"); SBAR(); } while (0)
 template <bool MLA>
 __device__ __forceinline__ void attn_core(const bf16_t* __restrict__ Qb, const bf16_t* __restrict__ Kh, const bf16_t* __restrict__ Vh, int seq, char* lds,
-                                          f32x16 (&o)[Cfg<MLA>::NCB], const int wid  ) {
+                                          f32x16 (&o)[Cfg<MLA>::NCB], const int wid  , const int g  ) {
     using CF = Cfg<MLA>;
     constexpr int NQ = CF::NQ, NCB = CF::NCB, SHM_V = CF::SHM_V, SHM_K = CF::SHM_K, LDQ = CF::LDQ, LDK = CF::LDK, LDV = CF::LDV;
     const int lane = lane_id_v(), tid = wid * 64 + lane, r32 = lane & 31, hi = lane >> 5;
-    char* V_lds = lds; char* K_lds = lds + 2 * SHM_V;
-    float* wsp = (float*)(lds + 2 * SHM_V + 2 * SHM_K) + wid * 64; float* al_l = wsp + 32;
-    float m2 = 0.f; f32x16 negm = f32x16{}, ol = f32x16{}; bf16x8 qr[NQ];
+    char* V_lds = lds; char* K_lds = lds + 4 * SHM_V;
+    float* wsp = (float*)(lds + 90112) + wid * 64; float* li_l = wsp; float* al_l = wsp + 32;
+    float m2 = 0.f, l_reg = 0.f; f32x16 negm = f32x16{}; bf16x8 qr[NQ];
 #pragma unroll
     for (int d = 0; d < NCB; ++d) o[d] = f32x16{};
     const bf16_t* Qw = Qb + (long)(wid * 32 + r32) * LDQ + hi * 8;
@@ -277,7 +315,7 @@
     for (int d0 = 0; d0 < NQ; ++d0) qr[d0] = *reinterpret_cast<const bf16x8*>(Qw + d0 * 16);
     const int vr0 = MLA ? (tid >> 3) : (tid >> 4), vc0 = MLA ? (tid & 7) * 8 : (tid & 15) * 8;
     const int vst0 = v_st<NCB>(vr0, vc0), vst1 = v_st<NCB>(32 + vr0, vc0);
-    const int kcA = MLA ? tid : tid, krA = MLA ? (kcA / 12) : (tid >> 3), kcolA = MLA ? (kcA % 12) * 8 : (tid & 7) * 8;
+    const int kcA = tid, krA = MLA ? (kcA / 12) : (tid >> 3), kcolA = MLA ? (kcA % 12) * 8 : (tid & 7) * 8;
     const int kcB = 512 + (tid & 255), krB = kcB / 12, kcolB = (kcB % 12) * 8;
     const int kstA = kswz<MLA>(krA, kcolA * 2), kstB = kswz<MLA>(krB, kcolB * 2);
     const int vb0 = (int)(uintptr_t)V_lds + v_rd_base(lane);
@@ -290,45 +328,62 @@
         sr_[i].a = *reinterpret_cast<const bf16x8*>(&Vh[(long)((k0) + vr0) * LDV + vc0]); \
         sr_[i].b = *reinterpret_cast<const bf16x8*>(&Vh[(long)((k0) + 32 + vr0) * LDV + vc0]); \
         sr_[i].c = *reinterpret_cast<const bf16x8*>(&Kh[(long)((k0) + krA) * LDK + kcolA]); } } while (0)
-#define SWRITE(bf, i) do { if constexpr (MLA) { \
-        *(bf16x8*)(V_lds + (bf) * SHM_V + vst0) = sr_[i].a; \
-        *(bf16x8*)(K_lds + (bf) * SHM_K + kstA) = sr_[i].b; \
-        if (tid < 256) *(bf16x8*)(K_lds + (bf) * SHM_K + kstB) = sr_[i].c; \
+#define SWRITE(ko, vo, i) do { if constexpr (MLA) { \
+        *(bf16x8*)(V_lds + (vo) + vst0) = sr_[i].a; \
+        *(bf16x8*)(K_lds + (ko) + kstA) = sr_[i].b; \
+        if (wid < 4) *(bf16x8*)(K_lds + (ko) + kstB) = sr_[i].c; \
     } else { \
-        *(bf16x8*)(V_lds + (bf) * SHM_V + vst0) = sr_[i].a; \
-        *(bf16x8*)(V_lds + (bf) * SHM_V + vst1) = sr_[i].b; \
-        *(bf16x8*)(K_lds + (bf) * SHM_K + kstA) = sr_[i].c; } } while (0)
+        *(bf16x8*)(V_lds + (vo) + vst0) = sr_[i].a; \
+        *(bf16x8*)(V_lds + (vo) + vst1) = sr_[i].b; \
+        *(bf16x8*)(K_lds + (ko) + kstA) = sr_[i].c; } } while (0)
 #define SWAIT() asm volatile("s_waitcnt vmcnt(3)" ::: "memory")
 #define RESC(a) do { if (__any((a) < 1.f)) { if (hi == 0) al_l[r32] = (a); asm volatile("s_waitcnt lgkmcnt(0)" ::: "memory"); \
-    _Pragma("unroll") for (int r = 0; r < 16; ++r) { const float al_ = al_l[crow(r, hi)]; ol[r] *= al_; _Pragma("unroll") for (int d = 0; d < NCB; ++d) o[d][r] *= al_; } } } while (0)
-    f32x16 pA0, pA1, pB0, pB1; float alA, alB; bf16x8 pa0, pa1, pa2, pa3; const int NT = seq / 64;
+    _Pragma("unroll") for (int r = 0; r < 16; ++r) { const float al_ = al_l[crow(r, hi)]; _Pragma("unroll") for (int d = 0; d < NCB; ++d) o[d][r] *= al_; } } } while (0)
+    f32x16 S0, S1; float alpha = 1.f; bf16x8 pa0, pa1, pa2, pa3; const int NT = seq / 64;
     constexpr int SE = 0, SO = 1;
-    SLOAD(SE, 0); asm volatile("s_waitcnt vmcnt(0)" ::: "memory"); SWRITE(0, SE); __syncthreads();
-    qkt<MLA>(pA0, pA1, K_lds, qr, negm, r32, hi); partialSM<true>(pA0, pA1, m2, negm, alA);
-    SLOAD(SO, 64); if (2 < NT) SLOAD(SE, 2 * 64);
-    SWAIT(); SWRITE(1, SO); __syncthreads();
-    for (int j = 1; j + 1 < NT; j += 2) {
-        SBAR(); qkt<MLA>(pB0, pB1, K_lds + SHM_K, qr, negm, r32, hi);
-        finishSM(pA0, pA1, pa0, pa1, pa2, pa3); SBAR();
-        SLOAD(SO, (j + 2) * 64); SBAR();
-        pv_all<NCB>(o, ol, vb0, pa0, pa1, pa2, pa3); partialSM<false>(pB0, pB1, m2, negm, alB);
-        __syncthreads(); SWAIT(); SWRITE(0, SE);
-        RESC(alB); __syncthreads();
-        SBAR(); qkt<MLA>(pA0, pA1, K_lds, qr, negm, r32, hi);
-        finishSM(pB0, pB1, pa0, pa1, pa2, pa3); SBAR();
-        if (j + 3 < NT) SLOAD(SE, (j + 3) * 64); SBAR();
-        pv_all<NCB>(o, ol, vb0 + SHM_V, pa0, pa1, pa2, pa3); partialSM<false>(pA0, pA1, m2, negm, alA);
-        __syncthreads(); SWAIT(); SWRITE(1, SO);
-        RESC(alA); __syncthreads();
-    }
-    SBAR(); qkt<MLA>(pB0, pB1, K_lds + SHM_K, qr, negm, r32, hi);
-    finishSM(pA0, pA1, pa0, pa1, pa2, pa3); SBAR();
-    pv_all<NCB>(o, ol, vb0, pa0, pa1, pa2, pa3); partialSM<false>(pB0, pB1, m2, negm, alB);
-    __syncthreads(); RESC(alB);
-    finishSM(pB0, pB1, pa0, pa1, pa2, pa3); SBAR();
-    pv_all<NCB>(o, ol, vb0 + SHM_V, pa0, pa1, pa2, pa3);
-#pragma unroll
-    for (int r = 0; r < 16; ++r) { const float rl = __builtin_amdgcn_rcpf(ol[r]);
+#define MSEG(j) do { const int j_ = (j); const bool doqk = j_ < NT, dopv = j_ > 0; \
+        const char* Ks_ = K_lds + (j_ % 3) * SHM_K; const int vb_ = vb0 + ((j_ - 1) & 3) * SHM_V; \
+        bf16x8 kf[2 * NQ]; s16x4 fa[8], fb[8]; \
+        if (doqk) { _Pragma("unroll") for (int d0 = 0; d0 < NQ; ++d0) { const int cb = (d0 * 16 + hi * 8) * 2; \
+            kf[2 * d0] = *reinterpret_cast<const bf16x8*>(Ks_ + kswz<MLA>(r32, cb)); kf[2 * d0 + 1] = *reinterpret_cast<const bf16x8*>(Ks_ + kswz<MLA>(32 + r32, cb)); } } \
+        if (dopv) { v_frag_read<NCB, 0>(fa, vb_); if constexpr (NCB == 2) v_frag_read<NCB, 1>(fb, vb_); }     \
+        SBAR(); \
+        if (doqk) { S0 = negm; S1 = negm; _Pragma("unroll") for (int d0 = 0; d0 < NQ; ++d0) { \
+            S0 = __builtin_amdgcn_mfma_f32_32x32x16_bf16(kf[2 * d0], qr[d0], S0, 0, 0, 0); S1 = __builtin_amdgcn_mfma_f32_32x32x16_bf16(kf[2 * d0 + 1], qr[d0], S1, 0, 0, 0); } } \
+        if (dopv) { if constexpr (NCB == 4) { SBAR(); v_frag_read<NCB, 1>(fb, vb_); }     \
+            LWAIT0(); \
+            if constexpr (NCB == 4) { pv_mma2(o[0], o[1], fa, fb, pa0, pa1, pa2, pa3); SBAR(); v_frag_read<NCB, 2>(fa, vb_); v_frag_read<NCB, 3>(fb, vb_); \
+                LWAIT0(); pv_mma2(o[2], o[NCB - 1], fa, fb, pa0, pa1, pa2, pa3); } \
+            else { pv_mma2(o[0], o[1], fa, fb, pa0, pa1, pa2, pa3); } } } while (0)
+#define VSEG(j) do { rowmax_adjust(S0, S1, m2, negm, alpha, (j) == 0); RESC(alpha); l_reg = l_reg * alpha + exp_pack(S0, S1, pa0, pa1, pa2, pa3); } while (0)
+    __syncthreads();
+    SLOAD(SE, 0); SLOAD(SO, 64); asm volatile("s_waitcnt vmcnt(0)" ::: "memory");
+    SWRITE(0, 0, SE); SWRITE(SHM_K, SHM_V, SO);
+    SLOAD(SE, 2 * 64); SLOAD(SO, 3 * 64);
+    __syncthreads();
+    { int g_ = g; asm volatile("" : "+s"(g_)); if (g_ == 1) __syncthreads(); }
+    for (int j = 0; j < NT; j += 2) {
+        SBAR(); MSEG(j); SBAR();
+        __syncthreads();
+        SBAR(); VSEG(j);
+        SWAIT(); if (j + 2 < NT) SWRITE(((j + 2) % 3) * SHM_K, ((j + 2) & 3) * SHM_V, SE);
+        if (!(MLA && PROBE_NOLOAD)) { const int tn = (j + 4 < NT) ? j + 4 : NT - 1; SLOAD(SE, tn * 64); } SBAR();
+        __syncthreads();
+        SBAR(); MSEG(j + 1); SBAR();
+        __syncthreads();
+        SBAR(); VSEG(j + 1);
+        SWAIT(); if (j + 3 < NT) SWRITE(((j + 3) % 3) * SHM_K, ((j + 3) & 3) * SHM_V, SO);
+        if (!(MLA && PROBE_NOLOAD)) { const int tn = (j + 5 < NT) ? j + 5 : NT - 1; SLOAD(SO, tn * 64); } SBAR();
+        __syncthreads();
+    }
+    SBAR(); MSEG(NT); SBAR();
+    { int g_ = g; asm volatile("" : "+s"(g_)); if (g_ == 0) __syncthreads(); }
+#undef MSEG
+#undef VSEG
+    asm volatile("s_waitcnt vmcnt(0)" ::: "memory");
+    if (hi == 0) li_l[r32] = l_reg; asm volatile("s_waitcnt lgkmcnt(0)" ::: "memory");
+#pragma unroll
+    for (int r = 0; r < 16; ++r) { const float rl = __builtin_amdgcn_rcpf(li_l[crow(r, hi)]);
 #pragma unroll
         for (int d = 0; d < NCB; ++d) o[d][r] *= rl; }
 #undef SLOAD
@@ -372,7 +427,7 @@
 
 struct EpiP1 {
     static constexpr bool PERM = true, AFTER_DRAIN = false;
-    bf16_t *CKV, *CQ, *KMLA, *GA, *DQ, *DK, *DV, *GD, *MG; float *SSKV, *SSQ; const cs_t *CS16, *CS8;
+    bf16_t *CKV, *CQ, *KMLA, *GA, *DQ, *DK, *DV, *GD, *MG; float *SSKV, *SSQ; const cs_t *CS16, *CS8; bool do_stats;
     __device__ __forceinline__ void operator()(EPI_ARGS) const {
         EPI_RECOMPUTE
         const int pm = u.pm, pn = u.pn; const bool lat = pm < 256;
@@ -400,7 +455,7 @@
                     }
                     else if (pn <= 4 || pn == 11 || pn == 12) {
 #pragma unroll
-                        for (int j = 0; j < 4; ++j) { v0[j] = v0[j] * sigmoidf_(v0[j]); v1[j] = v1[j] * sigmoidf_(v1[j]); }
+                        for (int j = 0; j < 4; ++j) { v0[j] = v0[j] * sigmoid_fast(v0[j]); v1[j] = v1[j] * sigmoid_fast(v1[j]); }
                         bf16_t* dst = (pn <= 4) ? GA + (size_t)row * 512 + (pn - 3) * 256 + lc : GD + (size_t)row * 512 + (pn - 11) * 256 + lc;
                         store8(dst, v0, v1);
                     }
@@ -410,13 +465,13 @@
                     else if (pn <= 10) { store8(DV + (size_t)kvrow * 512 + (pn - 9) * 256 + lc, v0, v1); }
                     else {
 #pragma unroll
-                        for (int j = 0; j < 4; ++j) { v0[j] = sigmoidf_(v0[j]); v1[j] = sigmoidf_(v1[j]); }
+                        for (int j = 0; j < 4; ++j) { v0[j] = sigmoid_fast(v0[j]); v1[j] = sigmoid_fast(v1[j]); }
                         store8(MG + (size_t)row * 2048 + (pn - 13) * 256 + lc, v0, v1);
                     }
                 }
                 if (pn <= 2) {
                     ssq += shflx(ssq, 16); ssq += shflx(ssq, 32);
-                    if (fq == 0) { if (pn == 0) atomicAdd(SSKV + kvrow, ssq); else if (lat) atomicAdd(SSQ + row, ssq); }
+                    if (fq == 0) { if (pn == 0) SSKV[(size_t)kvrow * 4 + wc] = ssq; else if (lat) SSQ[(size_t)row * 8 + (pn - 1) * 4 + wc] = ssq; }
                 }
             }
     }
@@ -432,7 +487,8 @@
 #pragma unroll
             for (int m = 0; m < 4; ++m) {
                 __builtin_amdgcn_sched_barrier(0); const int row = opq(row0 + ai * 128 + m * 16); const int s = row & (SEQ - 1), gr = s >> 6, gc = s & 63;
-                const float rs = 0.14724445f / sqrtf(SSQ[row] * (1.f / 384.f) + 1e-6f);
+                const f32x4 sa = *(const f32x4*)(SSQ + (size_t)row * 8), sb = *(const f32x4*)(SSQ + (size_t)row * 8 + 4);
+                const float rs = 0.14724445f / sqrtf((((sa[0] + sa[1]) + (sa[2] + sa[3])) + ((sb[0] + sb[1]) + (sb[2] + sb[3]))) * (1.f / 384.f) + 1e-6f);
 #pragma unroll
                 for (int bj = 0; bj < 2; ++bj) {
                     f32x4 v0 = acc[ai][bj][m][0] * rs, v1 = acc[ai][bj][m][1] * rs;
@@ -454,7 +510,8 @@
 #pragma unroll
             for (int m = 0; m < 4; ++m) {
                 __builtin_amdgcn_sched_barrier(0); const int row = opq(row0 + ai * 128 + m * 16);
-                const float rs = 1.f / sqrtf(SSKV[row] * (1.f / 256.f) + 1e-6f);
+                const f32x4 sa = *(const f32x4*)(SSKV + (size_t)row * 4);
+                const float rs = 1.f / sqrtf(((sa[0] + sa[1]) + (sa[2] + sa[3])) * (1.f / 256.f) + 1e-6f);
 #pragma unroll
                 for (int bj = 0; bj < 2; ++bj) {
                     const f32x4 v0 = acc[ai][bj][m][0] * rs, v1 = acc[ai][bj][m][1] * rs;
@@ -529,9 +586,11 @@
 constexpr size_t WS_GD = 523 * MiB;
 constexpr size_t WS_MG = 587 * MiB;
 constexpr size_t WS_QMLA = 843 * MiB;
-constexpr size_t WS_END = 939 * MiB;
+constexpr size_t WS_SSKVP = 939 * MiB, WS_SSQP = 941 * MiB;
+constexpr size_t WS_END = 944 * MiB;
+constexpr size_t OUT_XA = 96 * MiB, OUT_XD = 160 * MiB;
 constexpr size_t OUT_CKV = 0, OUT_CQ = 33 * MiB;
-constexpr int LDS_BYTES = 131072;
+constexpr int LDS_BYTES = 157696;
 
 struct Args {
     const float *x, *c, *ctx, *c_ctx, *w_mod, *b_mod, *w_in, *q_norm, *kv_norm, *w_uq, *w_ukv, *dlam, *subln, *w_oa, *w_ob, *w_out, *ln_g, *ln_b;
@@ -560,16 +619,34 @@
     const int G = gridDim.x, bid = blockIdx.x;
     const int gw = bid * 8 + wave, NGW = G * 8;
     unsigned char* ws = a.ws; unsigned char* ob = (unsigned char*)a.out;
-    float* SSKV = (float*)(ws + WS_SSKV); float* SSQ = (float*)(ws + WS_SSQ); float* MOD = (float*)(ws + WS_MOD);
+    float* SSKV = (float*)(ws + WS_SSKVP); float* SSQ = (float*)(ws + WS_SSQP); float* MOD = (float*)(ws + WS_MOD);
     cs_t* CS16 = (cs_t*)(ws + WS_CS16); cs_t* CS8 = (cs_t*)(ws + WS_CS8);
     bf16_t* WIN = (bf16_t*)(ws + WS_WIN); bf16_t* WUQ = (bf16_t*)(ws + WS_WUQ); bf16_t* WUKV = (bf16_t*)(ws + WS_WUKV);
     bf16_t* WOA = (bf16_t*)(ws + WS_WOA); bf16_t* WOB = (bf16_t*)(ws + WS_WOB); bf16_t* WOUT = (bf16_t*)(ws + WS_WOUT);
     bf16_t* HBF = (bf16_t*)(ws + WS_HBF); bf16_t* VMLA = (bf16_t*)(ws + WS_VMLA); bf16_t* Z = (bf16_t*)(ws + WS_Z);
     bf16_t* KMLA = (bf16_t*)(ws + WS_KMLA); bf16_t* GA = (bf16_t*)(ws + WS_GA); bf16_t* DQ = (bf16_t*)(ws + WS_DQ); bf16_t* DK = (bf16_t*)(ws + WS_DK);
     bf16_t* DV = (bf16_t*)(ws + WS_DV); bf16_t* GD = (bf16_t*)(ws + WS_GD); bf16_t* MG = (bf16_t*)(ws + WS_MG); bf16_t* QMLA = (bf16_t*)(ws + WS_QMLA);
-    bf16_t* CKV = (bf16_t*)(ob + OUT_CKV); bf16_t* CQ = (bf16_t*)(ob + OUT_CQ);
+    bf16_t* CKV = (bf16_t*)(ob + OUT_CKV); bf16_t* CQ = (bf16_t*)(ob + OUT_CQ); bf16_t* XA = (bf16_t*)(ob + OUT_XA); bf16_t* XD = (bf16_t*)(ob + OUT_XD);
     PG8_LAS unsigned char* ldsp = (PG8_LAS unsigned char*)lds;
 
+#ifndef REP1
+#define REP1 1
+#endif
+#ifndef REP2
+#define REP2 1
+#endif
+#ifndef REP3A
+#define REP3A 0
+#endif
+#ifndef REP3D
+#define REP3D 0
+#endif
+#ifndef REP4A
+#define REP4A 1
+#endif
+#ifndef REP4B
+#define REP4B 1
+#endif
 #ifndef PHMASK
 #define PHMASK 0xfff
 #endif
@@ -629,13 +706,14 @@
     }
     grid.sync();
 
-    if (PHMASK & (1 << 2)) {
+    if (PHMASK & (1 << 2)) for (int rep = 0; rep < REP1; ++rep) {
         pg8::Gemm g{HBF, WIN, MALL, NINP, 1024}; pg8::StaticOrder S; S.init(MALL, NINP, G, bid);
-        EpiP1 E{CKV, CQ, KMLA, GA, DQ, DK, DV, GD, MG, SSKV, SSQ, CS16, CS8};
+        EpiP1 E{CKV, CQ, KMLA, GA, DQ, DK, DV, GD, MG, SSKV, SSQ, CS16, CS8, rep == 0};
         pg8::gemm_phase<EpiP1, pg8::StaticOrder, true, true>(ldsp, g, S, E, wave);
     }
     grid.sync();
 
+    for (int rep = 0; rep < REP2; ++rep) {
     if (PHMASK & (1 << 3)) {
         pg8::Gemm g{CQ, WUQ, MLAT, 768, 384}; pg8::StaticOrder S; S.init(MLAT, 768, G, bid);
         EpiQ E{QMLA, SSQ, CS8};
@@ -646,26 +724,34 @@
         EpiKV E{KMLA, VMLA, SSKV};
         pg8::gemm_phase<EpiKV, pg8::StaticOrder, true, true>(ldsp, g, S, E, wave);
     }
+    }
     grid.sync();
 
     if (PHMASK & (3 << 5)) {
         float lam;
         { LANE_TID
         { const float s1 = wave_sum(a.dlam[lane] * a.dlam[64 + lane]), s2 = wave_sum(a.dlam[128 + lane] * a.dlam[192 + lane]); lam = __builtin_bit_cast(float, __builtin_amdgcn_readfirstlane(__builtin_bit_cast(int, __expf(s1) - __expf(s2) + 0.2f))); } }
-        const bool xcd_order = (G == 256);
-        const int nrounds = xcd_order ? 12 : (NB * 12 * 32 + G - 1) / G;
-        for (int rd = 0; rd < nrounds; ++rd) {
+        int grp;
+        { LANE_TID
+          int* tab = (int*)(lds + 92160); const int simd = (__builtin_amdgcn_s_getreg((1 << 11) | (4 << 6) | 4)) & 3;
+          __syncthreads(); if (lane == 0) tab[wave] = simd; __syncthreads();
+          int cnt = 0;
+#pragma unroll
+          for (int w = 0; w < 8; ++w) cnt += (w < wave && tab[w] == simd) ? 1 : 0;
+          grp = __builtin_amdgcn_readfirstlane(cnt > 0 ? 1 : 0); asm volatile("" : "+s"(grp)); __syncthreads(); }
+        const int nrounds = (NB * 12 * 32 + G - 1) / G;
+        for (int rdx = 0; rdx < nrounds + REP3A * 8 + REP3D * 4; ++rdx) {
+            const int rd = rdx < nrounds ? rdx : (rdx - nrounds < REP3A * 8 ? (rdx - nrounds) & 7 : 8 + ((rdx - nrounds - REP3A * 8) & 3));
             int b, hs, qb;
-            if (xcd_order) { b = bid & 7; qb = bid >> 3; hs = rd; }
-            else { const int idx = rd * G + bid; if (idx >= NB * 12 * 32) break; b = idx / (12 * 32); hs = (idx / 32) % 12; qb = idx % 32; }
+            { const int idx = rd * G + bid; if (idx >= NB * 12 * 32) break; b = idx & 7; qb = (idx >> 3) & 31; hs = idx >> 8; }
             const size_t qrow0 = (size_t)b * SEQ + qb * 256, krow0 = (size_t)b * SKV;
             __syncthreads();
-            LANE_TID
-            const int r32 = lane & 31, hi = lane >> 5;
             if (hs < 8) { if (PHMASK & (1 << 5)) {
                 f32x16 o[2];
-                att::attn_core<true>(QMLA + qrow0 * 768 + hs * 96, KMLA + krow0 * 768 + hs * 96, VMLA + krow0 * 512 + hs * 64, SKV, (char*)lds, o, wave);
-                char* T = (char*)lds + 51200 + wave * 8192; char* tw = T + hi * 512 + r32 * 2;
+                att::attn_core<true>(QMLA + qrow0 * 768 + hs * 96, KMLA + krow0 * 768 + hs * 96, VMLA + krow0 * 512 + hs * 64, SKV, (char*)lds, o, wave, grp);
+                LANE_TID
+                const int r32 = lane & 31, hi = lane >> 5;
+                char* T = (char*)lds + 92160 + wave * 8192; char* tw = T + hi * 512 + r32 * 2;
 #pragma unroll
                 for (int r = 0; r < 16; ++r)
 #pragma unroll
@@ -673,27 +759,30 @@
 #pragma unroll
                 for (int j = 0; j < 4; ++j) { const int id = j * 64 + lane, row = id >> 3, c8 = id & 7;
                     const u32x4 t = *(const u32x4*)(T + id * 16);
-                    bf16_t* gp = GA + (qrow0 + wave * 32 + row) * 512 + hs * 64 + c8 * 8; const u32x4 g = *(const u32x4*)gp;
+                    const size_t go = (qrow0 + wave * 32 + row) * 512 + hs * 64 + c8 * 8; const u32x4 g = *(const u32x4*)(GA + go);
                     u32x4 w; w.x = cvtpk(bflo(t.x) * bflo(g.x), bfhi(t.x) * bfhi(g.x)); w.y = cvtpk(bflo(t.y) * bflo(g.y), bfhi(t.y) * bfhi(g.y));
                     w.z = cvtpk(bflo(t.z) * bflo(g.z), bfhi(t.z) * bfhi(g.z)); w.w = cvtpk(bflo(t.w) * bflo(g.w), bfhi(t.w) * bfhi(g.w));
-                    *(u32x4*)gp = w; }
+                    *(u32x4*)(XA + go) = w; }
             } } else if (PHMASK & (1 << 6)) {
                 const int h = hs - 8;
-                unsigned* stash = (unsigned*)(lds + 51200 + wave * 8192) + lane;
                 f32x16 o[4];
-                att::attn_core<false>(DQ + qrow0 * 512 + h * 128, DK + krow0 * 512 + h * 128, DV + krow0 * 512 + h * 128, SKV, (char*)lds, o, wave);
+                att::attn_core<false>(DQ + qrow0 * 512 + h * 128, DK + krow0 * 512 + h * 128, DV + krow0 * 512 + h * 128, SKV, (char*)lds, o, wave, grp);
+                { unsigned* stash = (unsigned*)(lds + 92160 + wave * 8192) + lane_id_v();
 #pragma unroll
                 for (int d0 = 0; d0 < 4; ++d0)
 #pragma unroll
-                    for (int r = 0; r < 16; r += 2) stash[(d0 * 8 + (r >> 1)) * 64] = cvtpk(o[d0][r], o[d0][r + 1]);
-                att::attn_core<false>(DQ + qrow0 * 512 + h * 128 + 64, DK + krow0 * 512 + h * 128 + 64, DV + krow0 * 512 + h * 128, SKV, (char*)lds, o, wave);
+                    for (int r = 0; r < 16; r += 2) stash[(d0 * 8 + (r >> 1)) * 64] = cvtpk(o[d0][r], o[d0][r + 1]); }
+                att::attn_core<false>(DQ + qrow0 * 512 + h * 128 + 64, DK + krow0 * 512 + h * 128 + 64, DV + krow0 * 512 + h * 128, SKV, (char*)lds, o, wave, grp);
+                LANE_TID
+                const int r32 = lane & 31, hi = lane >> 5;
+                unsigned* stash = (unsigned*)(lds + 92160 + wave * 8192) + lane;
 #pragma unroll
                 for (int d0 = 0; d0 < 4; ++d0)
 #pragma unroll
                     for (int r = 0; r < 16; r += 2) { const unsigned w = stash[(d0 * 8 + (r >> 1)) * 64];
                         o[d0][r] = bflo(w) - lam * o[d0][r]; o[d0][r + 1] = bfhi(w) - lam * o[d0][r + 1]; }
                 asm volatile("s_waitcnt lgkmcnt(0)" ::: "memory"); SBAR();
-                char* T = (char*)lds + 51200 + wave * 8192; char* tw = T + hi * 1024 + r32 * 2;
+                char* T = (char*)lds + 92160 + wave * 8192; char* tw = T + hi * 1024 + r32 * 2;
 #pragma unroll
                 for (int r = 0; r < 16; ++r)
 #pragma unroll
@@ -709,28 +798,30 @@
                     for (int k = 0; k < 8; ++k) ss += e[k] * e[k];
                     ss += shflx(ss, 1); ss += shflx(ss, 2); ss += shflx(ss, 4); ss += shflx(ss, 8);
                     const float rs = 0.8f / sqrtf(ss * (1.f / 128.f) + 1e-5f);
-                    bf16_t* gp = GD + (qrow0 + wave * 32 + row) * 512 + h * 128 + c16 * 8; const u32x4 g = *(const u32x4*)gp;
+                    const size_t go = (qrow0 + wave * 32 + row) * 512 + h * 128 + c16 * 8; const u32x4 g = *(const u32x4*)(GD + go);
                     u32x4 w; w.x = cvtpk(e[0] * rs * sw0[0] * bflo(g.x), e[1] * rs * sw0[1] * bfhi(g.x)); w.y = cvtpk(e[2] * rs * sw0[2] * bflo(g.y), e[3] * rs * sw0[3] * bfhi(g.y));
                     w.z = cvtpk(e[4] * rs * sw1[0] * bflo(g.z), e[5] * rs * sw1[1] * bfhi(g.z)); w.w = cvtpk(e[6] * rs * sw1[2] * bflo(g.w), e[7] * rs * sw1[3] * bfhi(g.w));
-                    *(u32x4*)gp = w; }
+                    *(u32x4*)(XD + go) = w; }
             }
         }
     }
     grid.sync();
 
+    for (int rep = 0; rep < REP4A; ++rep) {
     if (PHMASK & (1 << 7)) {
-        pg8::Gemm g{GA, WOA, MLAT, 1024, 512}; pg8::StaticOrder S; S.init(MLAT, 1024, G, bid);
+        pg8::Gemm g{XA, WOA, MLAT, 1024, 512}; pg8::StaticOrder S; S.init(MLAT, 1024, G, bid);
         EpiZ<false> E{Z, MG};
         pg8::gemm_phase<EpiZ<false>, pg8::StaticOrder, true, true>(ldsp, g, S, E, wave);
     }
     if (PHMASK & (1 << 8)) {
-        pg8::Gemm g{GD, WOB, MLAT, 1024, 512}; pg8::StaticOrder S; S.init(MLAT, 1024, G, bid);
+        pg8::Gemm g{XD, WOB, MLAT, 1024, 512}; pg8::StaticOrder S; S.init(MLAT, 1024, G, bid);
         EpiZ<true> E{Z, MG + 1024};
         pg8::gemm_phase<EpiZ<true>, pg8::StaticOrder, true, true>(ldsp, g, S, E, wave);
     }
+    }
     grid.sync();
 
-    if (PHMASK & (1 << 9)) {
+    if (PHMASK & (1 << 9)) for (int rep = 0; rep < REP4B; ++rep) {
         pg8::Gemm g{Z, WOUT, MLAT, 1024, 1024}; pg8::StaticOrder S; S.init(MLAT, 1024, G, bid);
         EpiOut E{a.out, a.x, MOD};
         pg8::gemm_phase<EpiOut, pg8::StaticOrder, true, true>(ldsp, g, S, E, wave);
@@ -765,7 +856,6 @@
         grid = cus * 1;
     }
     if (grid < 0) return;
-    hipMemsetAsync((char*)d_ws, 0, CTL_ZERO_BYTES, stream);
     Args a{};
     a.x = (const float*)d_in[0]; a.c = (const float*)d_in[1]; a.ctx = (const float*)d_in[2]; a.c_ctx = (const float*)d_in[3]; a.w_mod = (const float*)d_in[4]; a.b_mod = (const float*)d_in[5];
     a.w_in = (const float*)d_in[6]; a.q_norm = (const float*)d_in[7]; a.kv_norm = (const float*)d_in[8]; a.w_uq = (const float*)d_in[9]; a.w_ukv = (const float*)d_in[10];
```

Result: no change. 5.628 ms (-1.8%).
